# Kernel optimization log

Hardware: AMD Instinct MI355X
Metric: run time of the kernel (lower is better)

Reference implementation:

```python
import jax
import jax.numpy as jnp
from jax import lax

D_MODEL = 2048
BATCH = 8
SEQ = 4096
DEPTH = 2

CTX_LEN = 256
GRID_W = 64
N_MOD = 9
D_FF = 5632
FFN_RES_WEIGHT = 0.5
EPS = 1e-6
POS_THETA = 10000.0
CHUNK = 64

D_GLA = D_MODEL // 2
GLA_HEADS = 4
GLA_DK = D_GLA // (2 * GLA_HEADS)
GLA_DV = D_GLA // GLA_HEADS
GLA_LOWRANK = 16
GLA_TAU = 16.0
GLA_LOG_DECAY_MIN = -1.0
D_RG = D_MODEL // 2
RG_BLOCKS = 8
RG_BLOCK = D_RG // RG_BLOCKS
RG_C = 8.0
CONV_W = 4
CONV_LEFT = 2
D_ML = D_MODEL
ML_HEADS = 8
ML_DV = D_ML // ML_HEADS
ML_DK = ML_DV // 2

AB_SIZES = (GLA_HEADS * GLA_DK, GLA_HEADS * GLA_DK, D_GLA, D_GLA, 2 * GLA_LOWRANK, D_RG, D_RG)
ML_SIZES = (ML_HEADS * ML_DK, ML_HEADS * ML_DK, D_ML, D_ML, 4 * ML_HEADS)
AB_COLS = sum(AB_SIZES)
ML_COLS = sum(ML_SIZES)
N_EVEN = (DEPTH + 1) // 2
N_ODD = DEPTH // 2


def rmsnorm(x, g):
    x32 = x.astype(jnp.float32)
    y = x32 * lax.rsqrt(jnp.mean(x32 * x32, axis=-1, keepdims=True) + EPS)
    return (y * g.astype(jnp.float32)).astype(x.dtype)


def modulate(h, g, shift, scale):
    return rmsnorm(h, g) * (1.0 + scale) + shift


def add_residual(h, y, g, gate, weight):
    return h + weight * gate * rmsnorm(y, g)


def swiglu(u, w_in, w_out):
    a, b = jnp.split(u @ w_in, 2, axis=-1)
    return (jax.nn.silu(a) * b) @ w_out


def ffn_sub(h, mod, ng, w_in, w_out, slot):
    u = modulate(h, ng[2 * slot], mod[:, :, 3 * slot], mod[:, :, 3 * slot + 1])
    return add_residual(h, swiglu(u, w_in, w_out), ng[2 * slot + 1], mod[:, :, 3 * slot + 2], FFN_RES_WEIGHT)


def split_cols(t, sizes):
    idx = []
    acc = 0
    for s in sizes[:-1]:
        acc += s
        idx.append(acc)
    return jnp.split(t, idx, axis=-1)


def to_heads(t, n_heads):
    b, l, _ = t.shape
    return t.reshape(b, l, n_heads, -1).transpose(0, 2, 1, 3)


def from_heads(t):
    b, h, l, d = t.shape
    return t.transpose(0, 2, 1, 3).reshape(b, l, h * d)


def to_chunks(t):
    n = t.shape[2] // CHUNK
    return jnp.moveaxis(t.reshape(t.shape[:2] + (n, CHUNK) + t.shape[3:]), 2, 0)


def from_chunks(t):
    t = jnp.moveaxis(t, 0, 2)
    return t.reshape(t.shape[:2] + (-1,) + t.shape[4:])


def pos_embed_2d(rows, dtype):
    row = jnp.repeat(jnp.arange(rows), GRID_W)
    col = jnp.tile(jnp.arange(GRID_W), rows)
    n_freq = D_MODEL // 4
    omega = POS_THETA ** (-jnp.arange(n_freq, dtype=jnp.float32) / n_freq)

    def enc(p):
        ang = p.astype(jnp.float32)[:, None] * omega[None, :]
        return jnp.concatenate([jnp.sin(ang), jnp.cos(ang)], axis=-1)

    return jnp.concatenate([enc(row), enc(col)], axis=-1).astype(dtype)


def dwconv_centred(t, w, b):
    l = t.shape[1]
    tp = jnp.pad(t, ((0, 0), (CONV_LEFT, CONV_W - 1 - CONV_LEFT), (0, 0)))
    y = b
    for tap in range(CONV_W):
        y = y + tp[:, tap:tap + l] * w[tap]
    return y


def blockdiag(t, w):
    b, l, _ = t.shape
    return jnp.einsum('blnc,ncd->blnd', t.reshape(b, l, RG_BLOCKS, RG_BLOCK), w).reshape(b, l, -1)


def lin_combine(left, right):
    a_l, b_l = left
    a_r, b_r = right
    return a_l * a_r, a_r * b_l + b_r


def rglru_dir(xb, w_a, b_a, w_i, b_i, lam, h0):
    f32 = jnp.float32
    r = jax.nn.sigmoid(blockdiag(xb, w_a.astype(f32)) + b_a.astype(f32))
    i = jax.nn.sigmoid(blockdiag(xb, w_i.astype(f32)) + b_i.astype(f32))
    log_a = -RG_C * r * jax.nn.softplus(-lam.astype(f32))
    a = jnp.exp(log_a)
    bx = jnp.sqrt(-jnp.expm1(2.0 * log_a)) * (i * xb)
    bx = bx.at[:, 0].add(a[:, 0] * h0)
    _, h = lax.associative_scan(lin_combine, (a, bx), axis=1)
    return h


def gla_scan(q, k, v, log_a, s0, readout):
    tril = jnp.tril(jnp.ones((CHUNK, CHUNK), dtype=bool))

    def body(s, inp):
        qc, kc, vc, lc = inp
        b = jnp.cumsum(lc, axis=2)
        b_last = b[:, :, -1:, :]
        s_new = jnp.exp(b_last[:, :, 0, :, None]) * s + jnp.einsum('bhjd,bhjv->bhdv', kc * jnp.exp(b_last - b), vc)
        if not readout:
            return s_new, None
        b_ref = b[:, :, CHUNK // 2:CHUNK // 2 + 1, :]
        scores = jnp.einsum('bhid,bhjd->bhij', qc * jnp.exp(b - b_ref), kc * jnp.exp(b_ref - b))
        scores = jnp.where(tril, scores, 0.0)
        o = jnp.einsum('bhij,bhjv->bhiv', scores, vc) + jnp.einsum('bhid,bhdv->bhiv', qc * jnp.exp(b), s)
        return s_new, o

    s_fin, o = lax.scan(body, s0, (to_chunks(q), to_chunks(k), to_chunks(v), to_chunks(log_a)))
    if not readout:
        return None, s_fin
    return from_chunks(o), s_fin


def mlstm_scan(q, k, v, i_pre, log_f, state, readout):
    tril = jnp.tril(jnp.ones((CHUNK, CHUNK), dtype=bool))

    def body(carry, inp):
        cm, nm, mm = carry
        qc, kc, vc, ic, fc = inp
        b = jnp.cumsum(fc, axis=-1)
        b_last = b[..., -1]
        g = b_last[..., None] - b + ic
        m_new = jnp.maximum(b_last + mm, jnp.max(g, axis=-1))
        wk = jnp.exp(g - m_new[..., None])
        decay = jnp.exp(b_last + mm - m_new)
        c_new = decay[..., None, None] * cm + jnp.einsum('bhj,bhjd,bhjv->bhdv', wk, kc, vc)
        n_new = decay[..., None] * nm + jnp.einsum('bhj,bhjd->bhd', wk, kc)
        if not readout:
            return (c_new, n_new, m_new), None
        d_log = jnp.where(tril, b[..., :, None] - b[..., None, :] + ic[..., None, :], -jnp.inf)
        inter = b + mm[..., None]
        m_row = jnp.maximum(inter, jnp.max(d_log, axis=-1))
        w_intra = jnp.exp(d_log - m_row[..., None])
        w_inter = jnp.exp(inter - m_row)
        s = jnp.einsum('bhid,bhjd->bhij', qc, kc) * w_intra
        num = jnp.einsum('bhij,bhjv->bhiv', s, vc) + w_inter[..., None] * jnp.einsum('bhid,bhdv->bhiv', qc, cm)
        den = jnp.sum(s, axis=-1) + w_inter * jnp.einsum('bhid,bhd->bhi', qc, nm)
        h = num / jnp.maximum(jnp.abs(den), jnp.exp(-m_row))[..., None]
        return (c_new, n_new, m_new), h

    st_fin, h = lax.scan(body, state, (to_chunks(q), to_chunks(k), to_chunks(v), to_chunks(i_pre), to_chunks(log_f)))
    if not readout:
        return None, st_fin
    return from_chunks(h), st_fin


def mixer_ab(u, state, w_in, w_alpha2, b_alpha, gla_g, conv_w, conv_b, w_a, b_a, w_i, b_i, lam, w_out, readout):
    f32 = jnp.float32
    s_f0, s_b0, r_f0, r_b0 = state
    q, k, v, g, lr, xr, gr = split_cols(u @ w_in, AB_SIZES)
    qh = to_heads(q.astype(f32), GLA_HEADS) * GLA_DK ** -0.5
    kh = to_heads(k.astype(f32), GLA_HEADS)
    vh = to_heads(v.astype(f32), GLA_HEADS)
    lr_f, lr_b = jnp.split(lr.astype(f32), 2, axis=-1)

    def log_decay(lr_d, d):
        z = lr_d @ w_alpha2[d].astype(f32) + b_alpha[d].astype(f32)
        return to_heads(jnp.maximum(jax.nn.log_sigmoid(z) / GLA_TAU, GLA_LOG_DECAY_MIN), GLA_HEADS)

    o_f, s_f = gla_scan(qh, kh, vh, log_decay(lr_f, 0), s_f0, readout)
    o_b, s_b = gla_scan(jnp.flip(qh, 2), jnp.flip(kh, 2), jnp.flip(vh, 2), jnp.flip(log_decay(lr_b, 1), 2), s_b0, readout)
    xb = dwconv_centred(xr, conv_w, conv_b).astype(f32)
    h_f = rglru_dir(xb, w_a[0], b_a[0], w_i[0], b_i[0], lam[0], r_f0)
    h_b = jnp.flip(rglru_dir(jnp.flip(xb, 1), w_a[1], b_a[1], w_i[1], b_i[1], lam[1], r_b0), 1)
    new_state = (s_f, s_b, h_f[:, -1], h_b[:, 0])
    if not readout:
        return None, new_state
    o = rmsnorm(o_f + jnp.flip(o_b, 2), gla_g)
    y_gla = from_heads(o).astype(u.dtype) * jax.nn.silu(g)
    y_rg = (h_f + h_b).astype(u.dtype) * jax.nn.gelu(gr)
    return jnp.concatenate([y_gla, y_rg], axis=-1) @ w_out, new_state


def mixer_c(u, state, w_in, b_gates, norm_g_h, w_out, readout):
    f32 = jnp.float32
    st_f0, st_b0 = state
    q, k, v, o, gates = split_cols(u @ w_in, ML_SIZES)
    gates = jnp.transpose(gates.astype(f32) + b_gates.astype(f32), (0, 2, 1))
    i_f, f_f, i_b, f_b = jnp.split(gates, 4, axis=1)
    qh = to_heads(q.astype(f32), ML_HEADS) * ML_DK ** -0.5
    kh = to_heads(k.astype(f32), ML_HEADS)
    vh = to_heads(v.astype(f32), ML_HEADS)
    h_f, st_f = mlstm_scan(qh, kh, vh, i_f, jax.nn.log_sigmoid(f_f), st_f0, readout)
    h_b, st_b = mlstm_scan(jnp.flip(qh, 2), jnp.flip(kh, 2), jnp.flip(vh, 2), jnp.flip(i_b, 2),
                           jnp.flip(jax.nn.log_sigmoid(f_b), 2), st_b0, readout)
    if not readout:
        return None, (st_f, st_b)
    h = rmsnorm(h_f + jnp.flip(h_b, 2), norm_g_h)
    return (jax.nn.sigmoid(o) * from_heads(h).astype(u.dtype)) @ w_out, (st_f, st_b)


def setup_inputs(seed: int = 0) -> dict:
    key = jax.random.key(seed)
    ks = jax.random.split(key, 32)
    f32 = jnp.float32

    def nrm(k, shape, scale):
        return scale * jax.random.normal(k, shape, f32)

    s = jax.random.uniform(ks[20], (N_EVEN, 2, D_RG), f32, 0.9, 0.999) ** (1.0 / RG_C)
    rg_lambda = jnp.log(s) - jnp.log1p(-s)
    ml_b_gates = jnp.concatenate([
        nrm(ks[24], (N_ODD, ML_HEADS), 0.1), 3.0 + nrm(ks[25], (N_ODD, ML_HEADS), 0.5),
        nrm(ks[26], (N_ODD, ML_HEADS), 0.1), 3.0 + nrm(ks[27], (N_ODD, ML_HEADS), 0.5)], axis=-1)
    return {
        "x": nrm(ks[0], (BATCH, SEQ, D_MODEL), 1.0),
        "c": nrm(ks[1], (BATCH, D_MODEL), 1.0),
        "ctx": nrm(ks[2], (BATCH, CTX_LEN, D_MODEL), 1.0),
        "c_ctx": nrm(ks[3], (D_MODEL,), 1.0),
        "w_mod": nrm(ks[4], (DEPTH, D_MODEL, N_MOD * D_MODEL), 0.5 * D_MODEL ** -0.5),
        "b_mod": nrm(ks[5], (DEPTH, N_MOD * D_MODEL), 0.01),
        "norm_g": 1.0 + nrm(ks[6], (DEPTH, 6, D_MODEL), 0.05),
        "ffn1_w_in": nrm(ks[7], (DEPTH, D_MODEL, 2 * D_FF), D_MODEL ** -0.5),
        "ffn1_w_out": nrm(ks[8], (DEPTH, D_FF, D_MODEL), D_FF ** -0.5),
        "ffn2_w_in": nrm(ks[9], (DEPTH, D_MODEL, 2 * D_FF), D_MODEL ** -0.5),
        "ffn2_w_out": nrm(ks[10], (DEPTH, D_FF, D_MODEL), D_FF ** -0.5),
        "ab_w_in": nrm(ks[11], (N_EVEN, D_MODEL, AB_COLS), D_MODEL ** -0.5),
        "gla_w_alpha2": nrm(ks[12], (N_EVEN, 2, GLA_LOWRANK, GLA_HEADS * GLA_DK), GLA_LOWRANK ** -0.5),
        "gla_b_alpha": nrm(ks[13], (N_EVEN, 2, GLA_HEADS * GLA_DK), 0.01),
        "gla_norm_g": 1.0 + nrm(ks[14], (N_EVEN, GLA_DV), 0.05),
        "rg_conv_w": nrm(ks[15], (N_EVEN, CONV_W, D_RG), CONV_W ** -0.5),
        "rg_conv_b": nrm(ks[16], (N_EVEN, D_RG), 0.01),
        "rg_w_a": nrm(ks[17], (N_EVEN, 2, RG_BLOCKS, RG_BLOCK, RG_BLOCK), RG_BLOCK ** -0.5),
        "rg_b_a": nrm(ks[18], (N_EVEN, 2, D_RG), 0.01),
        "rg_w_i": nrm(ks[19], (N_EVEN, 2, RG_BLOCKS, RG_BLOCK, RG_BLOCK), RG_BLOCK ** -0.5),
        "rg_b_i": nrm(ks[21], (N_EVEN, 2, D_RG), 0.01),
        "rg_lambda": rg_lambda,
        "ab_w_out": nrm(ks[22], (N_EVEN, D_GLA + D_RG, D_MODEL), (D_GLA + D_RG) ** -0.5),
        "ml_w_in": nrm(ks[23], (N_ODD, D_MODEL, ML_COLS), D_MODEL ** -0.5),
        "ml_b_gates": ml_b_gates,
        "ml_norm_g": 1.0 + nrm(ks[28], (N_ODD, ML_DV), 0.05),
        "ml_w_out": nrm(ks[29], (N_ODD, D_ML, D_MODEL), D_ML ** -0.5),
    }


def reference(x, c, ctx, c_ctx, w_mod, b_mod, norm_g, ffn1_w_in, ffn1_w_out, ffn2_w_in, ffn2_w_out,
              ab_w_in, gla_w_alpha2, gla_b_alpha, gla_norm_g, rg_conv_w, rg_conv_b, rg_w_a, rg_b_a,
              rg_w_i, rg_b_i, rg_lambda, ab_w_out, ml_w_in, ml_b_gates, ml_norm_g, ml_w_out):
    f32 = jnp.float32
    bsz, n_lat, _ = x.shape
    ROWS = n_lat // GRID_W
    h_lat = x + pos_embed_2d(ROWS, x.dtype)[None]
    h_ctx = ctx
    gla_zero = jnp.zeros((bsz, GLA_HEADS, GLA_DK, GLA_DV), f32)
    rg_zero = jnp.zeros((bsz, D_RG), f32)
    ml_zero = (jnp.zeros((bsz, ML_HEADS, ML_DK, ML_DV), f32), jnp.zeros((bsz, ML_HEADS, ML_DK), f32),
               jnp.zeros((bsz, ML_HEADS), f32))
    for layer in range(DEPTH):
        last = layer == DEPTH - 1
        ng = norm_g[layer]
        mod_lat = (jax.nn.silu(c) @ w_mod[layer] + b_mod[layer]).reshape(bsz, 1, N_MOD, D_MODEL)
        mod_ctx = (jax.nn.silu(c_ctx) @ w_mod[layer] + b_mod[layer]).reshape(1, 1, N_MOD, D_MODEL)
        h_ctx = ffn_sub(h_ctx, mod_ctx, ng, ffn1_w_in[layer], ffn1_w_out[layer], 0)
        h_lat = ffn_sub(h_lat, mod_lat, ng, ffn1_w_in[layer], ffn1_w_out[layer], 0)
        u_ctx = modulate(h_ctx, ng[2], mod_ctx[:, :, 3], mod_ctx[:, :, 4])
        u_lat = modulate(h_lat, ng[2], mod_lat[:, :, 3], mod_lat[:, :, 4])
        j = layer // 2
        if layer % 2 == 0:
            weights = (ab_w_in[j], gla_w_alpha2[j], gla_b_alpha[j], gla_norm_g[j], rg_conv_w[j], rg_conv_b[j],
                       rg_w_a[j], rg_b_a[j], rg_w_i[j], rg_b_i[j], rg_lambda[j], ab_w_out[j])
            y_ctx, ctx_state = mixer_ab(u_ctx, (gla_zero, gla_zero, rg_zero, rg_zero), *weights, readout=not last)
            y_lat, _ = mixer_ab(u_lat, ctx_state, *weights, readout=True)
        else:
            weights = (ml_w_in[j], ml_b_gates[j], ml_norm_g[j], ml_w_out[j])
            y_ctx, ctx_state = mixer_c(u_ctx, (ml_zero, ml_zero), *weights, readout=not last)
            y_lat, _ = mixer_c(u_lat, ctx_state, *weights, readout=True)
        h_lat = add_residual(h_lat, y_lat, ng[3], mod_lat[:, :, 5], 1.0)
        h_lat = ffn_sub(h_lat, mod_lat, ng, ffn2_w_in[layer], ffn2_w_out[layer], 2)
        if not last:
            h_ctx = add_residual(h_ctx, y_ctx, ng[3], mod_ctx[:, :, 5], 1.0)
            h_ctx = ffn_sub(h_ctx, mod_ctx, ng, ffn2_w_in[layer], ffn2_w_out[layer], 2)
    return h_lat
```

## Files before the change

kernel.hip:

```cpp
#include <hip/hip_runtime.h>
#include <cstdio>
#include <cstdint>
__device__ __forceinline__ int fresh_tid() { int t = threadIdx.x; asm volatile("" : "+v"(t)); return t; }
namespace pg8 {
#define PG8_LAS __attribute__((address_space(3)))
typedef unsigned short bf16_t;
typedef short bf16x8 __attribute__((ext_vector_type(8)));
typedef float f32x4 __attribute__((ext_vector_type(4)));
typedef unsigned u32x4 __attribute__((ext_vector_type(4)));
constexpr int BM = 256, BK = 64, HALF = 128, HTB = HALF * BK * 2  , STAGE_BYTES = 8 * HTB, NXCD = 8, WGM = 8;

__host__ __device__ __forceinline__ int lds_byte(int r, int c) { const int st = (r >> 4) * 2 + (c >> 5), rr = r & 15, cc = c & 31, ob = rr * 64 + cc * 2; return st * 1024 + (ob ^ (((ob >> 9) & 1) << 5)); }
__host__ __device__ __forceinline__ void stage_rc(int b, int& R, int& C) { const int st = b / 1024, sb = b % 1024, swz = sb ^ (((sb >> 9) & 1) << 5); R = (st >> 1) * 16 + swz / 64; C = (st & 1) * 32 + (swz % 64) / 2; }
__host__ __device__ __forceinline__ int perm32(int rho) { const int n = rho >> 4, i = rho & 15; return 8 * (i >> 2) + 4 * n + (i & 3); }

struct Unit { int pm, pn, pk, koff, nt; };
struct Gemm { const bf16_t* A; const bf16_t* Bt; int M, N, K; };

struct StaticOrder {
    int nM, nN, nwg, G, c, nt, pm0;
    __host__ __device__ void init(int M, int N, int G_, int c_, int K_ = 0, int pm0_ = 0) { nM = M / BM; nN = N / BM; nwg = nM * nN; G = G_; c = c_; nt = K_ / BK; pm0 = pm0_; }
    __host__ __device__ bool next(int i, Unit& u) const {
        const long L = (long)i * G + c; if (L >= nwg) return false;
        int wgid = (int)L; { const int q = nwg / NXCD, r = nwg % NXCD, xcd = wgid % NXCD, off = wgid / NXCD; wgid = (xcd < r ? xcd * (q + 1) : r * (q + 1) + (xcd - r) * q) + off; }
        const int nig = WGM * nN, gid = wgid / nig, fm = gid * WGM, gsz = (nM - fm) < WGM ? (nM - fm) : WGM;
        u.pm = pm0 + fm + ((wgid % nig) % gsz); u.pn = (wgid % nig) / gsz; u.pk = 0; u.koff = 0; u.nt = nt; return true;
    }
    __device__ __forceinline__ void a_ready(const Unit&) const {}
    __device__ __forceinline__ void done(const Unit&) const {}
};
struct MixedOrder : StaticOrder {
    int nMs, nS, nwgS, nts;
    __host__ __device__ void init(int M, int N, int G_, int c_, int K_, int pm0_, int Ms, int nS_) { StaticOrder::init(M, N, G_, c_, K_, pm0_); nMs = Ms / BM; nS = nS_; nwgS = nMs * nN * nS; nts = K_ / BK / nS_; }
    __host__ __device__ bool next(int i, Unit& u) const {
        const long L = (long)i * G + c; if (L < nwg) return StaticOrder::next(i, u);
        const int l = (int)(L - nwg); if (l >= nwgS) return false;
        u.pk = l % nS; const int t = l / nS; u.pm = t % nMs; u.pn = t / nMs; u.koff = u.pk * nts * BK; u.nt = nts; return true;
    }
};

__device__ __forceinline__ unsigned cvt_pk_bf16(float lo, float hi) { unsigned r; asm volatile("v_cvt_pk_bf16_f32 %0, %1, %2" : "=v"(r) : "v"(lo), "v"(hi)); return r; }
__device__ __forceinline__ float silu_f(float x) { return x * __builtin_amdgcn_rcpf(1.0f + __expf(-x)); }

struct EpiF32 {
    static constexpr bool PERM = false, AFTER_DRAIN = false;
    float* C; int ldc;
    __device__ __forceinline__ void operator()(const f32x4 (&acc)[2][2][4][2], const Unit& u, int wr, int wc, int fr, int fq) const {
        const int row0 = u.pm * BM + wr * 64 + fr, col0 = u.pn * BM + wc * 32 + 4 * fq;
#pragma unroll
        for (int ai = 0; ai < 2; ++ai)
#pragma unroll
            for (int m = 0; m < 4; ++m) { float* rowp = C + (size_t)(row0 + ai * HALF + m * 16) * ldc + col0;
#pragma unroll
                for (int bj = 0; bj < 2; ++bj)
#pragma unroll
                    for (int n = 0; n < 2; ++n) *(f32x4*)(rowp + bj * HALF + n * 16) = acc[ai][bj][m][n]; }
    }
};
struct EpiY {
    static constexpr bool PERM = true, AFTER_DRAIN = false;
    bf16_t* O; int ldc; float* P; size_t split_stride; int nt_full;
    __device__ __forceinline__ void operator()(const f32x4 (&acc)[2][2][4][2], const Unit& u, int wr, int wc, int fr, int fq) const {
        const int row0 = u.pm * BM + wr * 64 + fr, col0 = u.pn * BM + wc * 32 + 8 * fq;
        if (u.nt == nt_full) {
#pragma unroll
            for (int ai = 0; ai < 2; ++ai)
#pragma unroll
                for (int m = 0; m < 4; ++m) { bf16_t* rowp = O + (size_t)(row0 + ai * HALF + m * 16) * ldc + col0;
#pragma unroll
                    for (int bj = 0; bj < 2; ++bj) { const f32x4 v0 = acc[ai][bj][m][0], v1 = acc[ai][bj][m][1];
                        u32x4 w; w.x = cvt_pk_bf16(v0[0], v0[1]); w.y = cvt_pk_bf16(v0[2], v0[3]); w.z = cvt_pk_bf16(v1[0], v1[1]); w.w = cvt_pk_bf16(v1[2], v1[3]);
                        *(u32x4*)(rowp + bj * HALF) = w; } }
        } else {
            float* Pb = P + (size_t)u.pk * split_stride;
#pragma unroll
            for (int ai = 0; ai < 2; ++ai)
#pragma unroll
                for (int m = 0; m < 4; ++m) { float* rowp = Pb + (size_t)(row0 + ai * HALF + m * 16) * ldc + col0;
#pragma unroll
                    for (int bj = 0; bj < 2; ++bj) { *(f32x4*)(rowp + bj * HALF) = acc[ai][bj][m][0]; *(f32x4*)(rowp + bj * HALF + 4) = acc[ai][bj][m][1]; } }
        }
    }
};
struct EpiSwiglu {
    static constexpr bool PERM = true, AFTER_DRAIN = false;
    bf16_t* O; int ldc;
    __device__ __forceinline__ void operator()(const f32x4 (&acc)[2][2][4][2], const Unit& u, int wr, int wc, int fr, int fq) const {
        const int row0 = u.pm * BM + wr * 64 + fr, col0 = u.pn * HALF + wc * 32 + 8 * fq;
#pragma unroll
        for (int ai = 0; ai < 2; ++ai)
#pragma unroll
            for (int m = 0; m < 4; ++m) { bf16_t* rowp = O + (size_t)(row0 + ai * HALF + m * 16) * ldc + col0;
                const f32x4 a0 = acc[ai][0][m][0], a1 = acc[ai][0][m][1], b0 = acc[ai][1][m][0], b1 = acc[ai][1][m][1];
                f32x4 v0, v1;
#pragma unroll
                for (int j = 0; j < 4; ++j) { v0[j] = silu_f(a0[j]) * b0[j]; v1[j] = silu_f(a1[j]) * b1[j]; }
                u32x4 w; w.x = cvt_pk_bf16(v0[0], v0[1]); w.y = cvt_pk_bf16(v0[2], v0[3]); w.z = cvt_pk_bf16(v1[0], v1[1]); w.w = cvt_pk_bf16(v1[2], v1[3]);
                *(u32x4*)rowp = w; }
    }
};
struct EpiProj {
    static constexpr bool PERM = true, AFTER_DRAIN = false;
    bf16_t* O; int ldc; float* gates; int gate_pn;
    __device__ __forceinline__ void operator()(const f32x4 (&acc)[2][2][4][2], const Unit& u, int wr, int wc, int fr, int fq) const {
        const int row0 = u.pm * BM + wr * 64 + fr, col0 = u.pn * BM + wc * 32 + 8 * fq;
#pragma unroll
        for (int ai = 0; ai < 2; ++ai)
#pragma unroll
            for (int m = 0; m < 4; ++m) { bf16_t* rowp = O + (size_t)(row0 + ai * HALF + m * 16) * ldc + col0;
#pragma unroll
                for (int bj = 0; bj < 2; ++bj) { const f32x4 v0 = acc[ai][bj][m][0], v1 = acc[ai][bj][m][1];
                    u32x4 w; w.x = cvt_pk_bf16(v0[0], v0[1]); w.y = cvt_pk_bf16(v0[2], v0[3]); w.z = cvt_pk_bf16(v1[0], v1[1]); w.w = cvt_pk_bf16(v1[2], v1[3]);
                    *(u32x4*)(rowp + bj * HALF) = w; } }
        if (u.pn == gate_pn && wc == 0) {
#pragma unroll
            for (int ai = 0; ai < 2; ++ai)
#pragma unroll
                for (int m = 0; m < 4; ++m) { float* gp = gates + (size_t)(row0 + ai * HALF + m * 16) * 32 + 8 * fq;
                    *(f32x4*)gp = acc[ai][0][m][0]; *(f32x4*)(gp + 4) = acc[ai][0][m][1]; }
        }
    }
};

template <class Epi, class Sched, bool ALIGN_EPI = false, bool SP2 = false>
__device__ __forceinline__ void gemm_phase(PG8_LAS unsigned char* lds, const Gemm g, const Sched& S, const Epi& E) {
    const int tid = fresh_tid(), wid = __builtin_amdgcn_readfirstlane(tid >> 6), lane = tid & 63, wr = wid >> 2, wc = wid & 3, fr = lane & 15, fq = lane >> 4;
    const int ld = g.K;
    unsigned voffA[2], voffB[2];
#pragma unroll
    for (int i = 0; i < 2; ++i) { int R, C; stage_rc(tid * 16 + i * 8192, R, C); const int Rb = Epi::PERM ? ((R & ~31) + perm32(R & 31)) : R;
        voffA[i] = (unsigned)(R * ld + C) * 2u; voffB[i] = (unsigned)(Rb * ld + C) * 2u; }
    const size_t kstep = (size_t)(BK * 2);
    const size_t hstep = (size_t)HALF * ld * 2;
    const size_t tstep = 2 * hstep;
    const unsigned ldsw = (unsigned)wid * 1024u;
    const int aoff = lds_byte(wr * 64 + fr, fq * 8), boff = lds_byte(wc * 32 + fr, fq * 8);
#define PG8_SA(b, h) (((b) * 2 + (h)) * HTB)
#define PG8_SB(b, h) ((4 + (b) * 2 + (h)) * HTB)
#define PG8_STAGE(bufoff, gbase, voff) do { _Pragma("unroll") for (int _i = 0; _i < 2; ++_i) \
        __builtin_amdgcn_global_load_lds((const unsigned*)((const char*)(gbase) + (voff)[_i]), (PG8_LAS unsigned*)(lds + (bufoff) + ldsw + _i * 8192), 16, 0, 0); } while (0)
#define PG8_LDA(dst, b, h) do { _Pragma("unroll") for (int m = 0; m < 4; ++m) _Pragma("unroll") for (int k = 0; k < 2; ++k) dst[m][k] = *(const PG8_LAS bf16x8*)(lds + PG8_SA(b, h) + aoff + m * 2048 + k * 1024); } while (0)
#define PG8_LDB(dst, b, h) do { _Pragma("unroll") for (int n = 0; n < 2; ++n) _Pragma("unroll") for (int k = 0; k < 2; ++k) dst[n][k] = *(const PG8_LAS bf16x8*)(lds + PG8_SB(b, h) + boff + n * 2048 + k * 1024); } while (0)
#define PG8_MMA(ai, bj, At, Bt) do { __builtin_amdgcn_s_setprio(1); _Pragma("unroll") for (int m = 0; m < 4; ++m) _Pragma("unroll") for (int n = 0; n < 2; ++n) _Pragma("unroll") for (int k = 0; k < 2; ++k) \
        acc[ai][bj][m][n] = __builtin_amdgcn_mfma_f32_16x16x32_bf16(Bt[n][k], At[m][k], acc[ai][bj][m][n], 0, 0, 0); __builtin_amdgcn_s_setprio(0); } while (0)
#define PG8_WAIT_V(n) asm volatile("s_waitcnt vmcnt(" #n ")" ::: "memory")
#define PG8_WAIT_L(n) asm volatile("s_waitcnt lgkmcnt(" #n ")" ::: "memory")
#define PG8_BAR __builtin_amdgcn_s_barrier()
#define PG8_SCHED __builtin_amdgcn_sched_barrier(0)
    Unit cur, nxt; int ui = 0;
    if (!S.next(0, cur)) return;
    int nt = cur.nt;
    f32x4 acc[2][2][4][2];
#pragma unroll
    for (int a = 0; a < 2; ++a)
#pragma unroll
        for (int b = 0; b < 2; ++b)
#pragma unroll
            for (int m = 0; m < 4; ++m)
#pragma unroll
                for (int n = 0; n < 2; ++n) acc[a][b][m][n] = (f32x4){0.f, 0.f, 0.f, 0.f};
    bf16x8 At[4][2], B0[2][2], B1[2][2];
    const char* cA = (const char*)g.A + (size_t)cur.pm * tstep + (size_t)cur.koff * 2; const char* cB = (const char*)g.Bt + (size_t)cur.pn * tstep + (size_t)cur.koff * 2;
    S.a_ready(cur);
    if constexpr (SP2) {
        PG8_STAGE(PG8_SB(0, 0), cB, voffB); PG8_STAGE(PG8_SB(0, 1), cB + hstep, voffB); PG8_STAGE(PG8_SA(0, 0), cA, voffA); PG8_STAGE(PG8_SA(0, 1), cA + hstep, voffA);
        if (wr == 1) PG8_BAR;
        PG8_WAIT_V(2); PG8_BAR;
        PG8_STAGE(PG8_SB(1, 0), cB + kstep, voffB); PG8_STAGE(PG8_SA(1, 0), cA + kstep, voffA); PG8_STAGE(PG8_SB(1, 1), cB + hstep + kstep, voffB);
        PG8_WAIT_V(6); PG8_BAR;
    } else {
        PG8_STAGE(PG8_SB(0, 0), cB, voffB); PG8_STAGE(PG8_SA(0, 0), cA, voffA); PG8_STAGE(PG8_SB(0, 1), cB + hstep, voffB); PG8_STAGE(PG8_SA(0, 1), cA + hstep, voffA);
        if (wr == 1) PG8_BAR;
        PG8_WAIT_V(4); PG8_BAR;
        PG8_STAGE(PG8_SB(1, 0), cB + kstep, voffB); PG8_STAGE(PG8_SA(1, 0), cA + kstep, voffA); PG8_STAGE(PG8_SB(1, 1), cB + hstep + kstep, voffB);
        PG8_WAIT_V(6); PG8_BAR;
    }
    for (;;) {
        const bool has_next = S.next(ui + 1, nxt);
        const char* nA = has_next ? (const char*)g.A + (size_t)nxt.pm * tstep + (size_t)nxt.koff * 2 : cA; const char* nB = has_next ? (const char*)g.Bt + (size_t)nxt.pn * tstep + (size_t)nxt.koff * 2 : cB;
        for (int t = 0; t < nt; t += 2) {
            const bool last = (t == nt - 2);
            const char* a1 = cA + (size_t)(t + 1) * kstep;
            const char* a2 = last ? nA : cA + (size_t)(t + 2) * kstep; const char* b2 = last ? nB : cB + (size_t)(t + 2) * kstep;
            const char* a3 = a2 + kstep; const char* b3 = b2 + kstep;
            if (last && has_next) S.a_ready(nxt);
            if constexpr (SP2) {
            PG8_LDB(B0, 0, 0); PG8_LDB(B1, 0, 1); PG8_SCHED; PG8_LDA(At, 0, 0); PG8_STAGE(PG8_SA(1, 1), a1 + hstep, voffA);
            PG8_WAIT_V(8); PG8_WAIT_L(0); PG8_BAR; PG8_MMA(0, 0, At, B0); PG8_MMA(0, 1, At, B1); PG8_BAR; PG8_SCHED;
            PG8_LDA(At, 0, 1); PG8_STAGE(PG8_SB(0, 0), b2, voffB); PG8_STAGE(PG8_SB(0, 1), b2 + hstep, voffB); PG8_STAGE(PG8_SA(0, 0), a2, voffA);
            PG8_WAIT_V(8); PG8_WAIT_L(0); PG8_BAR; PG8_MMA(1, 0, At, B0); PG8_MMA(1, 1, At, B1); PG8_BAR; PG8_SCHED;
            PG8_LDB(B0, 1, 0); PG8_LDB(B1, 1, 1); PG8_SCHED; PG8_LDA(At, 1, 0); PG8_STAGE(PG8_SA(0, 1), a2 + hstep, voffA);
            PG8_WAIT_V(8); PG8_WAIT_L(0); PG8_BAR; PG8_MMA(0, 0, At, B0); PG8_MMA(0, 1, At, B1); PG8_BAR; PG8_SCHED;
            PG8_LDA(At, 1, 1); PG8_STAGE(PG8_SB(1, 0), b3, voffB); PG8_STAGE(PG8_SB(1, 1), b3 + hstep, voffB); PG8_STAGE(PG8_SA(1, 0), a3, voffA);
            PG8_WAIT_V(8); PG8_WAIT_L(0); PG8_BAR; PG8_MMA(1, 0, At, B0); PG8_MMA(1, 1, At, B1); PG8_BAR; PG8_SCHED;
            } else {
            PG8_LDB(B0, 0, 0); PG8_SCHED; PG8_LDA(At, 0, 0); PG8_STAGE(PG8_SA(1, 1), a1 + hstep, voffA);
            PG8_WAIT_L(8); PG8_BAR; PG8_WAIT_L(0); PG8_MMA(0, 0, At, B0); PG8_BAR; PG8_SCHED;
            PG8_LDB(B1, 0, 1); PG8_STAGE(PG8_SB(0, 0), b2, voffB);
            PG8_BAR; PG8_WAIT_L(0); PG8_MMA(0, 1, At, B1); PG8_BAR;
            PG8_LDA(At, 0, 1); PG8_STAGE(PG8_SA(0, 0), a2, voffA);
            PG8_BAR; PG8_WAIT_L(0); PG8_MMA(1, 0, At, B0); PG8_BAR; PG8_SCHED;
            PG8_STAGE(PG8_SB(0, 1), b2 + hstep, voffB);
            PG8_WAIT_V(6); PG8_BAR; PG8_MMA(1, 1, At, B1); PG8_BAR;
            PG8_LDB(B0, 1, 0); PG8_SCHED; PG8_LDA(At, 1, 0); PG8_STAGE(PG8_SA(0, 1), a2 + hstep, voffA);
            PG8_WAIT_L(8); PG8_BAR; PG8_WAIT_L(0); PG8_MMA(0, 0, At, B0); PG8_BAR; PG8_SCHED;
            PG8_LDB(B1, 1, 1); PG8_STAGE(PG8_SB(1, 0), b3, voffB);
            PG8_BAR; PG8_WAIT_L(0); PG8_MMA(0, 1, At, B1); PG8_BAR;
            PG8_LDA(At, 1, 1); PG8_STAGE(PG8_SA(1, 0), a3, voffA);
            PG8_BAR; PG8_WAIT_L(0); PG8_MMA(1, 0, At, B0); PG8_BAR; PG8_SCHED;
            PG8_STAGE(PG8_SB(1, 1), b3 + hstep, voffB);
            PG8_WAIT_V(6); PG8_BAR; PG8_MMA(1, 1, At, B1); PG8_BAR;
            }
        }
        if constexpr (ALIGN_EPI) { if (wr == 0) PG8_BAR; }
        if constexpr (!Epi::AFTER_DRAIN) { E(acc, cur, wr, wc, fr, fq); S.done(cur); }
        if (!has_next) break;
#pragma unroll
        for (int a = 0; a < 2; ++a)
#pragma unroll
            for (int b = 0; b < 2; ++b)
#pragma unroll
                for (int m = 0; m < 4; ++m)
#pragma unroll
                    for (int n = 0; n < 2; ++n) acc[a][b][m][n] = (f32x4){0.f, 0.f, 0.f, 0.f};
        cur = nxt; cA = nA; cB = nB; ++ui; nt = cur.nt;
        if constexpr (ALIGN_EPI) { if (wr == 1) PG8_BAR; }
    }
    PG8_WAIT_V(0);
    if constexpr (!ALIGN_EPI) { if (wr == 0) PG8_BAR; }
    PG8_BAR;
    if constexpr (Epi::AFTER_DRAIN) { E.fused(acc, cur, wr, wc, fr, fq, lds, wid, lane); S.done(cur); }
#undef PG8_SA
#undef PG8_SB
#undef PG8_STAGE
#undef PG8_LDA
#undef PG8_LDB
#undef PG8_MMA
#undef PG8_WAIT_V
#undef PG8_WAIT_L
#undef PG8_BAR
#undef PG8_SCHED
}
}

#ifndef PG8_SP2
#define PG8_SP2 true
#endif
#ifndef PG8_ALIGN
#define PG8_ALIGN true
#endif

constexpr int NWAVES = 8;
constexpr int D = 2048, NB = 8, SEQ = 4096, CTXL = 256, DFF = 5632, NMOD = 9;
constexpr int MC = NB * CTXL;
constexpr int MLAT = NB * SEQ;
constexpr int M = MC + MLAT;
constexpr int NP0 = 5376, NP1 = 6400;
constexpr int NCH = (CTXL + SEQ) / 64;
constexpr float EPS = 1e-6f;
constexpr float QSCALE = 0.08838834764831845f;

constexpr size_t MiB = 1u << 20;
constexpr size_t WS_CTL = 0, CTL_ZERO_BYTES = 1 * MiB;
constexpr size_t WS_MOD = 1 * MiB;
constexpr size_t WS_GATES = 3 * MiB;
constexpr size_t WS_WRG = 8 * MiB;
constexpr size_t WS_PE = 9 * MiB;
constexpr size_t WS_HCTX = 10 * MiB;
constexpr size_t WS_W = 26 * MiB;
constexpr size_t W_F1I = WS_W, W_F1O = W_F1I + 44 * MiB, W_F2I = W_F1O + 22 * MiB, W_F2O = W_F2I + 44 * MiB, W_MI = W_F2O + 22 * MiB, W_MO = W_MI + 25 * MiB;
constexpr size_t WS_U = 192 * MiB;
constexpr size_t WS_Y = 328 * MiB;
constexpr size_t WS_BIG = 600 * MiB;
constexpr size_t WS_YC = 1025 * MiB;
constexpr size_t WS_END = 1089 * MiB;
static_assert(W_MO + 8 * MiB <= WS_U && WS_U + (size_t)M * D * 2 <= WS_Y && WS_Y + (size_t)M * D * 4 <= WS_BIG && WS_BIG + (size_t)M * NP1 * 2 <= WS_YC && WS_YC + (size_t)4 * MC * D * 4 <= WS_END, "ws map");
constexpr int CW_BAR = 4096;

constexpr int SCR_BYTES = 151552;
constexpr int LDSCTL_OFF = SCR_BYTES;
constexpr int LDS_BYTES = 155648;

#define GAS __attribute__((address_space(1)))
#define LAS __attribute__((address_space(3)))
typedef unsigned short bf16;
typedef float f32x4 __attribute__((ext_vector_type(4)));
typedef float f32x2 __attribute__((ext_vector_type(2)));
typedef short bf16x8 __attribute__((ext_vector_type(8)));
typedef short bf16x4 __attribute__((ext_vector_type(4)));
typedef unsigned u32x4 __attribute__((ext_vector_type(4)));
typedef unsigned u32x2 __attribute__((ext_vector_type(2)));
#define LDS_WAIT() asm volatile("s_waitcnt lgkmcnt(0)" ::: "memory")
__device__ __forceinline__ unsigned f2bf(float f) { unsigned u = __builtin_bit_cast(unsigned, f); return (u + 0x7fffu + ((u >> 16) & 1u)) >> 16; }
__device__ __forceinline__ unsigned pk2(float lo, float hi) { return pg8::cvt_pk_bf16(lo, hi); }
__device__ __forceinline__ float bflo(unsigned w) { return __uint_as_float(w << 16); }
__device__ __forceinline__ float bfhi(unsigned w) { return __uint_as_float(w & 0xffff0000u); }
__device__ __forceinline__ float wave_sum(float v) {
#pragma unroll
    for (int o = 1; o < 64; o <<= 1) v += __shfl_xor(v, o);
    return v;
}
__device__ __forceinline__ float sigmoid_f(float x) { return __builtin_amdgcn_rcpf(1.0f + __expf(-x)); }
__device__ __forceinline__ float silu_f(float x) { return x * sigmoid_f(x); }
__device__ __forceinline__ float logsig_f(float z) { return fminf(z, 0.f) - __logf(1.0f + __expf(-fabsf(z))); }
__device__ __forceinline__ float gelu_tanh_f(float x) { const float u = 0.7978845608028654f * (x + 0.044715f * x * x * x); const float t = 1.0f - 2.0f * __builtin_amdgcn_rcpf(1.0f + __expf(2.0f * u)); return 0.5f * x * (1.0f + t); }

#define XB_TMO      128
#define XB_XCNT(j)  (256  + 64 * (j))
#define XB_XSUB(j)  (1280 + 64 * (j))
#define XB_XGEN(j)  (2304 + 64 * (j))
#define XB_TOP      3328
#define XB_TOPGEN   3392
#define XCD_BAR_WORDS 3456
#define XB_SPIN_CAP (1u << 18)

__device__ __forceinline__ unsigned xb_ld(unsigned* p)              { return __hip_atomic_load(p, __ATOMIC_RELAXED, __HIP_MEMORY_SCOPE_AGENT); }
__device__ __forceinline__ unsigned xb_add(unsigned* p, unsigned v) { return __hip_atomic_fetch_add(p, v, __ATOMIC_RELAXED, __HIP_MEMORY_SCOPE_AGENT); }
__device__ __forceinline__ unsigned xb_xcc_id() { return (unsigned)__builtin_amdgcn_s_getreg((3 << 11) | 20) & 0xFu; }
#define XB_SPIN(cond, bar) do { unsigned _sp = 0; while (cond) { __builtin_amdgcn_s_sleep(1); \
    if ((++_sp & 255u) == 0u) { if (xb_ld(&(bar)[XB_TMO])) break; if (_sp > XB_SPIN_CAP) { atomicAdd(&(bar)[XB_TMO], 1u); break; } } } } while (0)

struct XcdBarrier {
    unsigned* bar; unsigned x;
    volatile LAS unsigned* st;
};

__device__ __forceinline__ XcdBarrier xcd_barrier_post(unsigned* bar, volatile LAS unsigned* st) {
    XcdBarrier b; b.bar = bar; b.x = xb_xcc_id(); b.st = st;
    if (threadIdx.x == 0) (void)xb_add(&bar[XB_XCNT(b.x)], 1u);
    return b;
}
__device__ __forceinline__ void xcd_barrier_complete(unsigned* bar, unsigned x, unsigned& nloc, unsigned& nx) {
    const unsigned G = gridDim.x * gridDim.y * gridDim.z;
    unsigned sum, cnt, mine, sp = 0u;
    for (;;) {
        sum = 0u; cnt = 0u; mine = 0u;
#pragma unroll
        for (unsigned j = 0; j < 16; ++j) { const unsigned c = xb_ld(&bar[XB_XCNT(j)]); sum += c; cnt += (c > 0u) ? 1u : 0u; mine = (j == x) ? c : mine; }
        if (sum == G) break;
        __builtin_amdgcn_s_sleep(1);
        if ((++sp & 255u) == 0u) { if (xb_ld(&bar[XB_TMO])) break; if (sp > XB_SPIN_CAP) { atomicAdd(&bar[XB_TMO], 1u); break; } }
    }
    nloc = mine > 0u ? mine : 1u; nx = cnt > 0u ? cnt : 1u;
}

__device__ __forceinline__ void xcd_barrier(const XcdBarrier& b) {
    asm volatile("s_waitcnt vmcnt(0)" ::: "memory");
    __syncthreads();
    if (threadIdx.x == 0) {
        unsigned* bar = b.bar;
        __builtin_amdgcn_s_waitcnt(0);
        unsigned nloc = b.st[0], nx = b.st[1];
        if (nloc == 0u) { xcd_barrier_complete(bar, b.x, nloc, nx); b.st[0] = nloc; b.st[1] = nx; }
        const unsigned old = xb_add(&bar[XB_XSUB(b.x)], 1u);
        const unsigned gen = old / nloc;
        if (old + 1u == (gen + 1u) * nloc) {
            __builtin_amdgcn_fence(__ATOMIC_RELEASE, "agent");
            asm volatile("s_waitcnt vmcnt(0)" ::: "memory");
            const unsigned og = xb_add(&bar[XB_TOP], 1u);
            const unsigned tg = og / nx;
            if (og + 1u == (tg + 1u) * nx) xb_add(&bar[XB_TOPGEN], 1u);
            else XB_SPIN(xb_ld(&bar[XB_TOPGEN]) == tg, bar);
            __builtin_amdgcn_fence(__ATOMIC_ACQUIRE, "agent");
            xb_add(&bar[XB_XGEN(b.x)], 1u);
            asm volatile("s_waitcnt vmcnt(0)" ::: "memory");
        } else {
            XB_SPIN(xb_ld(&bar[XB_XGEN(b.x)]) == gen, bar);
            __builtin_amdgcn_fence(__ATOMIC_ACQUIRE, "agent");
            asm volatile("s_waitcnt vmcnt(0)" ::: "memory");
        }
    }
    __syncthreads();
}

struct Args { const float* in[27]; float* out; unsigned char* ws; int ph_lo, ph_hi; };
struct Frame {
    LAS unsigned char* lds;
    int G, wg, NGW;
    float* out; unsigned char* ws;
    const Args& A;
};
enum { I_X = 0, I_C, I_CTX, I_CCTX, I_WMOD, I_BMOD, I_NORMG, I_F1WI, I_F1WO, I_F2WI, I_F2WO, I_ABWI, I_WALPHA2, I_BALPHA, I_GLANG, I_CONVW, I_CONVB, I_RGWA, I_RGBA, I_RGWI, I_RGBI, I_LAM, I_ABWO, I_MLWI, I_MLBG, I_MLNG, I_MLWO };

__device__ __forceinline__ void pre_mod(Frame& F) {
    const int tid_ = fresh_tid(); const int lane_ = tid_ & 63, wave_ = __builtin_amdgcn_readfirstlane(tid_ >> 6), gw_ = F.wg * NWAVES + wave_; (void)lane_; (void)gw_;
    LAS float* sc = (LAS float*)F.lds;
    LAS float* red = (LAS float*)(F.lds + 9 * 2048 * 4);
    for (int i = tid_; i < 9 * 2048; i += 512) { const int bb = i >> 11, k = i & 2047; const float v = bb < 8 ? F.A.in[I_C][bb * 2048 + k] : F.A.in[I_CCTX][k]; sc[i] = v * (1.0f / (1.0f + expf(-v))); }
    __syncthreads();
    float* MOD = (float*)(F.ws + WS_MOD);
    const int q = tid_ & 15, kg = tid_ >> 4;
    for (int item = F.wg; item < 2 * 288; item += F.G) {
        const int layer = item / 288, col0 = (item % 288) * 64;
        const float* wp = F.A.in[I_WMOD] + ((size_t)layer * 2048 + (size_t)kg * 64) * 18432 + col0 + 4 * q;
        f32x4 acc[9];
#pragma unroll
        for (int bb = 0; bb < 9; ++bb) acc[bb] = (f32x4){0.f, 0.f, 0.f, 0.f};
#pragma unroll 4
        for (int kk = 0; kk < 64; ++kk) {
            const f32x4 w = *(const f32x4*)(wp + (size_t)kk * 18432);
#pragma unroll
            for (int bb = 0; bb < 9; ++bb) acc[bb] += w * sc[bb * 2048 + kg * 64 + kk];
        }
#pragma unroll
        for (int bb = 0; bb < 9; ++bb)
#pragma unroll
            for (int e = 0; e < 4; ++e) { float v = acc[bb][e]; v += __shfl_xor(v, 16); v += __shfl_xor(v, 32); acc[bb][e] = v; }
        __syncthreads();
        if (lane_ < 16) {
#pragma unroll
            for (int bb = 0; bb < 9; ++bb) *(LAS f32x4*)(red + (wave_ * 9 + bb) * 64 + 4 * q) = acc[bb];
        }
        __syncthreads();
        for (int t = tid_; t < 9 * 64; t += 512) { const int bb = t >> 6, ci = t & 63; float s = F.A.in[I_BMOD][layer * 18432 + col0 + ci];
#pragma unroll
            for (int w = 0; w < 8; ++w) s += red[(w * 9 + bb) * 64 + ci];
            MOD[((size_t)layer * 9 + bb) * 18432 + col0 + ci] = s; }
    }
    __syncthreads();
}
__device__ __forceinline__ void pre_pe(Frame& F) {
    const int tid_ = fresh_tid(); const int lane_ = tid_ & 63, wave_ = __builtin_amdgcn_readfirstlane(tid_ >> 6), gw_ = F.wg * NWAVES + wave_; (void)lane_; (void)gw_;
    float* PE = (float*)(F.ws + WS_PE);
    for (int i = F.wg * 512 + tid_; i < 64 * 512; i += F.G * 512) {
        const int p = i >> 9, f = i & 511;
        const float om = (float)exp2(-(double)f * (13.287712379549449 / 512.0));
        const float angf = (float)p * om; const double x = (double)angf;
        const double kf = rint(x * 0.6366197723675814);
        double r = fma(-kf, 1.5707963267948966, x); r = fma(-kf, 6.123233995736766e-17, r);
        const int k = ((int)kf) & 3; const double r2 = r * r;
        const double sp = r * (1.0 + r2 * (-1.0 / 6.0 + r2 * (1.0 / 120.0 + r2 * (-1.0 / 5040.0 + r2 * (1.0 / 362880.0 + r2 * (-1.0 / 39916800.0 + r2 * (1.0 / 6227020800.0)))))));
        const double cp = 1.0 + r2 * (-0.5 + r2 * (1.0 / 24.0 + r2 * (-1.0 / 720.0 + r2 * (1.0 / 40320.0 + r2 * (-1.0 / 3628800.0 + r2 * (1.0 / 479001600.0))))));
        const double s = (k == 0) ? sp : (k == 1) ? cp : (k == 2) ? -sp : -cp;
        const double c = (k == 0) ? cp : (k == 1) ? -sp : (k == 2) ? -cp : sp;
        PE[p * 1024 + f] = (float)s; PE[p * 1024 + 512 + f] = (float)c;
    }
}
template <int MAP> __device__ __forceinline__ int cvt_row(int n) {
    if (MAP == 1) return n < DFF ? ((n >> 7) << 8) + (n & 127) : (((n - DFF) >> 7) << 8) + 128 + ((n - DFF) & 127);
    if (MAP == 2) return n < 3072 ? n : (n < 3104 ? n + 2048 : n - 32);
    return n;
}
template <int MAP> __device__ __forceinline__ void cvt_item(const float* W, int K, int N, bf16* WT, LAS float* scr, int item, int lane) {
    const int nblk = N / 32, kb = item / nblk, nb = item % nblk, k0 = 64 * kb, n0 = 32 * nb;
#pragma unroll 8
    for (int i = 0; i < 32; ++i) { const int kk = 2 * i + (lane >> 5); scr[kk * 33 + (lane & 31)] = W[(size_t)(k0 + kk) * N + n0 + (lane & 31)]; }
    LDS_WAIT(); asm volatile("" ::: "memory");
    const int c = lane & 7;
#pragma unroll
    for (int j = 0; j < 4; ++j) { const int n = (lane >> 3) + 8 * j; const LAS float* s = scr + (8 * c) * 33 + n;
        u32x4 o; o.x = pk2(s[0 * 33], s[1 * 33]); o.y = pk2(s[2 * 33], s[3 * 33]); o.z = pk2(s[4 * 33], s[5 * 33]); o.w = pk2(s[6 * 33], s[7 * 33]);
        *(u32x4*)(WT + (size_t)cvt_row<MAP>(n0 + n) * K + k0 + 8 * c) = o; }
    LDS_WAIT(); asm volatile("" ::: "memory");
}
template <int LAYER> __device__ __forceinline__ void cvt_layer(Frame& F) {
    const int tid_ = fresh_tid(); const int lane_ = tid_ & 63, wave_ = __builtin_amdgcn_readfirstlane(tid_ >> 6), gw_ = F.wg * NWAVES + wave_; (void)lane_; (void)gw_;
    LAS float* scr = (LAS float*)(F.lds + wave_ * 16384);
    constexpr int I0 = 32 * 352, I1 = 88 * 64, I4 = LAYER == 0 ? 32 * 161 : 32 * 193, I5 = 32 * 64, I6 = LAYER == 0 ? 256 : 0;
    constexpr int NITEMS = 2 * I0 + 2 * I1 + I4 + I5 + I6;
    const float* f1i = F.A.in[I_F1WI] + (size_t)LAYER * D * 2 * DFF; const float* f1o = F.A.in[I_F1WO] + (size_t)LAYER * DFF * D;
    const float* f2i = F.A.in[I_F2WI] + (size_t)LAYER * D * 2 * DFF; const float* f2o = F.A.in[I_F2WO] + (size_t)LAYER * DFF * D;
    for (int it = gw_; it < NITEMS; it += F.NGW) {
        int r = it;
        if (r < I0) { cvt_item<1>(f1i, D, 2 * DFF, (bf16*)(F.ws + W_F1I), scr, r, lane_); continue; } r -= I0;
        if (r < I1) { cvt_item<0>(f1o, DFF, D, (bf16*)(F.ws + W_F1O), scr, r, lane_); continue; } r -= I1;
        if (r < I0) { cvt_item<1>(f2i, D, 2 * DFF, (bf16*)(F.ws + W_F2I), scr, r, lane_); continue; } r -= I0;
        if (r < I1) { cvt_item<0>(f2o, DFF, D, (bf16*)(F.ws + W_F2O), scr, r, lane_); continue; } r -= I1;
        if (r < I4) { if (LAYER == 0) cvt_item<2>(F.A.in[I_ABWI], D, 5152, (bf16*)(F.ws + W_MI), scr, r, lane_); else cvt_item<0>(F.A.in[I_MLWI], D, 6176, (bf16*)(F.ws + W_MI), scr, r, lane_); continue; } r -= I4;
        if (r < I5) { cvt_item<0>(LAYER == 0 ? F.A.in[I_ABWO] : F.A.in[I_MLWO], D, D, (bf16*)(F.ws + W_MO), scr, r, lane_); continue; } r -= I5;
        if (LAYER == 0) { const int mi = r >> 3, sub = r & 7, dir = mi >> 4, mat = (mi >> 3) & 1, n = mi & 7;
            const float* src = (mat ? F.A.in[I_RGWI] : F.A.in[I_RGWA]) + (size_t)(dir * 8 + n) * 128 * 128;
            cvt_item<0>(src, 128, 128, (bf16*)(F.ws + WS_WRG) + (size_t)mi * 128 * 128, scr, sub, lane_); }
    }
    constexpr int PR0 = LAYER == 0 ? 5152 : 6176, PR1 = LAYER == 0 ? NP0 : NP1;
    u32x4* z = (u32x4*)((bf16*)(F.ws + W_MI) + (size_t)PR0 * D);
    for (int i = F.wg * 512 + tid_; i < (PR1 - PR0) * D / 8; i += F.G * 512) z[i] = (u32x4){0u, 0u, 0u, 0u};
}

__device__ __forceinline__ float* hrow(Frame& F, int r) { return r < MC ? (float*)(F.ws + WS_HCTX) + (size_t)r * D : F.out + (size_t)(r - MC) * D; }
template <bool INIT, bool HAS_Y, bool HAS_U>
__device__ __forceinline__ void nrm_rows(Frame& F, int row_lo, int row_hi, float wgt, const float* gpost, const float* mod_g, int gate_slot,
                                         const float* gpre, const float* mod_u, int shift_slot, int scale_slot) {
    const int tid_ = fresh_tid(); const int lane_ = tid_ & 63, wave_ = __builtin_amdgcn_readfirstlane(tid_ >> 6);
    constexpr int R = 8;
    const bf16* Yb = (const bf16*)(F.ws + WS_Y); bf16* U = (bf16*)(F.ws + WS_U); const float* PE = (const float*)(F.ws + WS_PE);
    LAS float* PS = (LAS float*)F.lds;
    const int col = 256 * wave_ + 4 * lane_;
    const int nblk = (row_hi - row_lo) / R;
    int cur_bb = -1;
    f32x4 gp = (f32x4){0.f, 0.f, 0.f, 0.f}, gt = gp, gn = gp, sh = gp, sc = gp;
    if (HAS_Y) gp = *(const f32x4*)(gpost + col);
    if (HAS_U) gn = *(const f32x4*)(gpre + col);
    __syncthreads();
    for (int blk = F.wg; blk < nblk; blk += F.G) {
        const int r0 = row_lo + blk * R;
        const int bb = r0 < MC ? 8 : (r0 - MC) >> 12;
        if (bb != cur_bb) { cur_bb = bb;
            if (HAS_Y) gt = *(const f32x4*)(mod_g + ((size_t)bb * 9 + gate_slot) * D + col);
            if (HAS_U) { sh = *(const f32x4*)(mod_u + ((size_t)bb * 9 + shift_slot) * D + col); sc = *(const f32x4*)(mod_u + ((size_t)bb * 9 + scale_slot) * D + col) + 1.0f; } }
        f32x4 hv[R];
#pragma unroll
        for (int i = 0; i < R; ++i) { const int r = r0 + i;
            if (INIT) {
                if (r < MC) hv[i] = *(const f32x4*)(F.A.in[I_CTX] + (size_t)r * D + col);
                else { const int t = (r - MC) & (SEQ - 1), prow = t >> 6, pcol = t & 63;
                    const f32x4 xv = *(const f32x4*)(F.A.in[I_X] + (size_t)(r - MC) * D + col);
                    const f32x4 pv = col < 1024 ? *(const f32x4*)(PE + prow * 1024 + col) : *(const f32x4*)(PE + pcol * 1024 + col - 1024);
                    hv[i] = xv + pv; }
            } else hv[i] = *(const f32x4*)(hrow(F, r) + col);
        }
        if (HAS_Y) {
            f32x4 yv[R];
#pragma unroll
            for (int i = 0; i < R; ++i) {
                if (r0 < MC) { const float* yc = (const float*)(F.ws + WS_YC) + (size_t)(r0 + i) * D + col;
                    yv[i] = (*(const f32x4*)yc + *(const f32x4*)(yc + (size_t)MC * D)) + (*(const f32x4*)(yc + (size_t)2 * MC * D) + *(const f32x4*)(yc + (size_t)3 * MC * D)); }
                else { const u32x2 w = *(const u32x2*)(Yb + (size_t)(r0 + i) * D + col); yv[i] = (f32x4){bflo(w.x), bfhi(w.x), bflo(w.y), bfhi(w.y)}; } }
#pragma unroll
            for (int i = 0; i < R; ++i) { const float ss = wave_sum((yv[i].x * yv[i].x + yv[i].y * yv[i].y) + (yv[i].z * yv[i].z + yv[i].w * yv[i].w)); if (lane_ == 0) PS[i * 8 + wave_] = ss; }
            asm volatile("s_waitcnt lgkmcnt(0)" ::: "memory"); __builtin_amdgcn_s_barrier(); asm volatile("" ::: "memory");
#pragma unroll
            for (int i = 0; i < R; ++i) { const f32x4 p0 = *(const LAS f32x4*)(PS + i * 8), p1 = *(const LAS f32x4*)(PS + i * 8 + 4);
                const float tot = ((p0.x + p0.y) + (p0.z + p0.w)) + ((p1.x + p1.y) + (p1.z + p1.w));
                const float r1 = rsqrtf(tot * (1.0f / D) + EPS) * wgt;
                hv[i] = hv[i] + gt * (yv[i] * r1 * gp); }
        }
        if (INIT || HAS_Y) {
#pragma unroll
            for (int i = 0; i < R; ++i) *(f32x4*)(hrow(F, r0 + i) + col) = hv[i];
        }
        if (HAS_U) {
#pragma unroll
            for (int i = 0; i < R; ++i) { const float ss = wave_sum((hv[i].x * hv[i].x + hv[i].y * hv[i].y) + (hv[i].z * hv[i].z + hv[i].w * hv[i].w)); if (lane_ == 0) PS[64 + i * 8 + wave_] = ss; }
            asm volatile("s_waitcnt lgkmcnt(0)" ::: "memory"); __builtin_amdgcn_s_barrier(); asm volatile("" ::: "memory");
#pragma unroll
            for (int i = 0; i < R; ++i) { const f32x4 p0 = *(const LAS f32x4*)(PS + 64 + i * 8), p1 = *(const LAS f32x4*)(PS + 64 + i * 8 + 4);
                const float tot = ((p0.x + p0.y) + (p0.z + p0.w)) + ((p1.x + p1.y) + (p1.z + p1.w));
                const float r2 = rsqrtf(tot * (1.0f / D) + EPS);
                const f32x4 u = (hv[i] * r2 * gn) * sc + sh;
                u32x2 w; w.x = pk2(u.x, u.y); w.y = pk2(u.z, u.w);
                *(u32x2*)(U + (size_t)(r0 + i) * D + col) = w; }
        }
        if (!HAS_Y || !HAS_U) { asm volatile("s_waitcnt lgkmcnt(0)" ::: "memory"); __builtin_amdgcn_s_barrier(); asm volatile("" ::: "memory"); }
    }
    __syncthreads();
}

__device__ __forceinline__ void unpack8(const u32x4 v, float (&f)[8]) { f[0] = bflo(v.x); f[1] = bfhi(v.x); f[2] = bflo(v.y); f[3] = bfhi(v.y); f[4] = bflo(v.z); f[5] = bfhi(v.z); f[6] = bflo(v.w); f[7] = bfhi(v.w); }
__device__ __forceinline__ u32x4 pack8(const float (&f)[8]) { u32x4 o; o.x = pk2(f[0], f[1]); o.y = pk2(f[2], f[3]); o.z = pk2(f[4], f[5]); o.w = pk2(f[6], f[7]); return o; }
__device__ __forceinline__ void comb0_rows(Frame& F, int row_lo, int row_hi) {
    const int tid_ = fresh_tid(); const int lane_ = tid_ & 63, wave_ = __builtin_amdgcn_readfirstlane(tid_ >> 6), gw_ = F.wg * NWAVES + wave_; (void)lane_; (void)gw_;
    const bf16* OFb = (const bf16*)(F.ws + WS_Y); const bf16* OBb = OFb + (size_t)M * 1024; const bf16* HFb = OBb + (size_t)M * 1024; const bf16* HBb = HFb + (size_t)M * 1024;
    const bf16* P = (const bf16*)(F.ws + WS_BIG); bf16* U = (bf16*)(F.ws + WS_U); const float* gg = F.A.in[I_GLANG];
    const int e0 = 16 * lane_;
    for (int r = row_lo + gw_; r < row_hi; r += F.NGW) {
#pragma unroll
        for (int part = 0; part < 2; ++part) {
            const bf16* fa = (part ? HFb : OFb) + (size_t)r * 1024 + e0; const bf16* fb = (part ? HBb : OBb) + (size_t)r * 1024 + e0;
            const bf16* gp = P + (size_t)r * NP0 + (part ? 4096 : 2048) + e0;
            float a[2][8], b8[8], g[2][8];
            unpack8(*(const u32x4*)fa, a[0]); unpack8(*(const u32x4*)(fa + 8), a[1]);
            unpack8(*(const u32x4*)fb, b8);
#pragma unroll
            for (int e = 0; e < 8; ++e) a[0][e] += b8[e];
            unpack8(*(const u32x4*)(fb + 8), b8);
#pragma unroll
            for (int e = 0; e < 8; ++e) a[1][e] += b8[e];
            unpack8(*(const u32x4*)gp, g[0]); unpack8(*(const u32x4*)(gp + 8), g[1]);
            float o[2][8];
            if (part == 0) {
                float ss = 0.f;
#pragma unroll
                for (int c = 0; c < 2; ++c)
#pragma unroll
                    for (int e = 0; e < 8; ++e) ss += a[c][e] * a[c][e];
                ss += __shfl_xor(ss, 1); ss += __shfl_xor(ss, 2); ss += __shfl_xor(ss, 4); ss += __shfl_xor(ss, 8);
                const float rr = rsqrtf(ss * (1.0f / 256.0f) + EPS);
#pragma unroll
                for (int c = 0; c < 2; ++c)
#pragma unroll
                    for (int e = 0; e < 8; ++e) o[c][e] = a[c][e] * rr * gg[(e0 & 255) + 8 * c + e] * silu_f(g[c][e]);
            } else {
#pragma unroll
                for (int c = 0; c < 2; ++c)
#pragma unroll
                    for (int e = 0; e < 8; ++e) o[c][e] = a[c][e] * gelu_tanh_f(g[c][e]);
            }
            bf16* up = U + (size_t)r * D + part * 1024 + e0;
            *(u32x4*)up = pack8(o[0]); *(u32x4*)(up + 8) = pack8(o[1]);
        }
    }
}
__device__ __forceinline__ void comb1_rows(Frame& F, int row_lo, int row_hi) {
    const int tid_ = fresh_tid(); const int lane_ = tid_ & 63, wave_ = __builtin_amdgcn_readfirstlane(tid_ >> 6), gw_ = F.wg * NWAVES + wave_; (void)lane_; (void)gw_;
    const bf16* HFb = (const bf16*)(F.ws + WS_Y); const bf16* HBb = HFb + (size_t)M * D;
    const bf16* P = (const bf16*)(F.ws + WS_BIG); bf16* U = (bf16*)(F.ws + WS_U); const float* gg = F.A.in[I_MLNG];
    const int e0 = 32 * lane_;
    for (int r = row_lo + gw_; r < row_hi; r += F.NGW) {
        float a[32]; float ss = 0.f;
#pragma unroll
        for (int c = 0; c < 4; ++c) { float x8[8], y8[8]; unpack8(*(const u32x4*)(HFb + (size_t)r * D + e0 + 8 * c), x8); unpack8(*(const u32x4*)(HBb + (size_t)r * D + e0 + 8 * c), y8);
#pragma unroll
            for (int e = 0; e < 8; ++e) { a[8 * c + e] = x8[e] + y8[e]; ss += a[8 * c + e] * a[8 * c + e]; } }
        ss += __shfl_xor(ss, 1); ss += __shfl_xor(ss, 2); ss += __shfl_xor(ss, 4);
        const float rr = rsqrtf(ss * (1.0f / 256.0f) + EPS);
#pragma unroll
        for (int c = 0; c < 4; ++c) { float g8[8], o8[8]; unpack8(*(const u32x4*)(P + (size_t)r * NP1 + 4096 + e0 + 8 * c), g8);
#pragma unroll
            for (int e = 0; e < 8; ++e) o8[e] = a[8 * c + e] * rr * gg[((e0 + 8 * c) & 255) + e] * sigmoid_f(g8[e]);
            *(u32x4*)(U + (size_t)r * D + e0 + 8 * c) = pack8(o8); }
    }
}

#define WG_BAR() do { asm volatile("s_waitcnt lgkmcnt(0)" ::: "memory"); __builtin_amdgcn_s_barrier(); asm volatile("" ::: "memory"); } while (0)
__device__ __forceinline__ int chunk_rlo(int b, int dir, int c) {
    return c < 4 ? b * CTXL + (dir ? (CTXL - 64 - 64 * c) : 64 * c) : MC + b * SEQ + (dir ? (SEQ - 64 - 64 * (c - 4)) : 64 * (c - 4));
}
__device__ __forceinline__ bf16x8 tr_frag(LAS unsigned char* tile, int pitch, int k0, int c0, int lane) {
    const int g = lane >> 4, q = (lane & 15) >> 2, p = lane & 3;
    LAS unsigned char* a0 = tile + (k0 + 8 * g + q) * pitch + (c0 + 4 * p) * 2;
    const bf16x4 lo = __builtin_amdgcn_ds_read_tr16_b64_v4i16((LAS bf16x4*)a0);
    const bf16x4 hi = __builtin_amdgcn_ds_read_tr16_b64_v4i16((LAS bf16x4*)(a0 + 4 * pitch));
    return __builtin_shufflevector(lo, hi, 0, 1, 2, 3, 4, 5, 6, 7);
}
__device__ __forceinline__ u32x4 scale8(const u32x4 v, float s) {
    u32x4 o; o.x = pk2(bflo(v.x) * s, bfhi(v.x) * s); o.y = pk2(bflo(v.y) * s, bfhi(v.y) * s); o.z = pk2(bflo(v.z) * s, bfhi(v.z) * s); o.w = pk2(bflo(v.w) * s, bfhi(v.w) * s); return o;
}
__device__ __forceinline__ float wave_incl_sum(float x, int lane) {
#pragma unroll
    for (int o = 1; o < 64; o <<= 1) { const float t = __shfl_up(x, o); if (lane >= o) x += t; }
    return x;
}
__device__ __forceinline__ float wave_incl_max(float x, int lane) {
#pragma unroll
    for (int o = 1; o < 64; o <<= 1) { const float t = __shfl_up(x, o); if (lane >= o) x = fmaxf(x, t); }
    return x;
}

template <int MODE>
__device__ __forceinline__ void chain_scan(LAS unsigned char* lds,
        const bf16* __restrict__ proj, const int NP, const int qcol, const int kcol, const int vcol,
        const float* __restrict__ gates, const int gcol, const int b, const int dir,
        bf16* __restrict__ outb, const int out_ld, const int ocol, const bool ctx_out,
        const float* __restrict__ w2, const float* __restrict__ ba, const float bias_i, const float bias_f) {
    const int tid = fresh_tid(); const int lane = tid & 63, wave = __builtin_amdgcn_readfirstlane(tid >> 6);
    constexpr int NVB = MODE ? 9 : 8;
    constexpr int PQ = 272, PV = 304, PP = 144;
    constexpr int O_QS = 0, O_KS = 17408, O_QH = 34816, O_KH = 52224, O_VS = 69632, O_PS = 89088, O_SB = 98304, O_SM = 137472;
    LAS float* LR = (LAS float*)(lds + O_SM);
    LAS float* TOT = (LAS float*)(lds + O_SM + 4096);
    LAS float* FIRST = (LAS float*)(lds + O_SM + 8192);
    LAS float* DEC = (LAS float*)(lds + O_SM + 8704);
    LAS float* A_ = (LAS float*)(lds + O_SM);
    LAS float* MI = A_ + 64; LAS float* WI = A_ + 128; LAS float* WK = A_ + 192; LAS float* MR = A_ + 256; LAS float* DEN = A_ + 320; LAS float* DECS = A_ + 384;
    const int fr = lane & 15, fq = lane >> 4;

    __syncthreads();
    for (int i = tid; i < (9216 + 39168) / 16; i += 512) *(LAS u32x4*)(lds + O_PS + 16 * i) = (u32x4){0u, 0u, 0u, 0u};
    if (MODE) { if (tid < 64) { *(LAS u32x4*)(lds + O_VS + tid * PV + 256) = (u32x4){0x3F80u, 0u, 0u, 0u}; *(LAS u32x4*)(lds + O_VS + tid * PV + 272) = (u32x4){0u, 0u, 0u, 0u}; } }
    f32x4 S[NVB];
#pragma unroll
    for (int v = 0; v < NVB; ++v) S[v] = (f32x4){0.f, 0.f, 0.f, 0.f};
    float mst = 0.f;
    const int dp = tid & 63, d0 = 2 * dp, jg = wave;
    f32x2 w2r[16]; f32x2 bar = (f32x2){0.f, 0.f};
    if (MODE == 0) {
#pragma unroll
        for (int r = 0; r < 16; ++r) w2r[r] = *(const f32x2*)(w2 + r * 512 + d0);
        bar = *(const f32x2*)(ba + d0);
    }
    const int sj0 = tid >> 4, sj1 = (tid + 512) >> 4, sch = tid & 15;
    u32x4 pq[2], pk[2], pv[2]; f32x2 plr = (f32x2){0.f, 0.f}; float pgi = 0.f, pgf = 0.f;
#define CH_PREFETCH(cc) do { const int rl_ = chunk_rlo(b, dir, (cc)); \
        { const int row_ = dir ? rl_ + 63 - sj0 : rl_ + sj0; const bf16* rp_ = proj + (size_t)row_ * NP + 8 * sch; pq[0] = *(const u32x4*)(rp_ + qcol); pk[0] = *(const u32x4*)(rp_ + kcol); pv[0] = *(const u32x4*)(rp_ + vcol); } \
        { const int row_ = dir ? rl_ + 63 - sj1 : rl_ + sj1; const bf16* rp_ = proj + (size_t)row_ * NP + 8 * sch; pq[1] = *(const u32x4*)(rp_ + qcol); pk[1] = *(const u32x4*)(rp_ + kcol); pv[1] = *(const u32x4*)(rp_ + vcol); } \
        if (MODE == 0) { const int j_ = 8 * wave + (lane >> 3); const int row_ = dir ? rl_ + 63 - j_ : rl_ + j_; plr = *(const f32x2*)(gates + (size_t)row_ * 32 + gcol + 2 * (lane & 7)); } \
        else { if (wave == 0) { const int row_ = dir ? rl_ + 63 - lane : rl_ + lane; pgi = gates[(size_t)row_ * 32 + gcol]; pgf = gates[(size_t)row_ * 32 + gcol + 8]; } } } while (0)
    CH_PREFETCH(0);
    for (int c = 0; c < NCH; ++c) {
        const int rl = chunk_rlo(b, dir, c);
        *(LAS u32x4*)(lds + O_QS + sj0 * PQ + 16 * sch) = pq[0]; *(LAS u32x4*)(lds + O_QS + sj1 * PQ + 16 * sch) = pq[1];
        *(LAS u32x4*)(lds + O_KS + sj0 * PQ + 16 * sch) = pk[0]; *(LAS u32x4*)(lds + O_KS + sj1 * PQ + 16 * sch) = pk[1];
        *(LAS u32x4*)(lds + O_VS + sj0 * PV + 16 * sch) = pv[0]; *(LAS u32x4*)(lds + O_VS + sj1 * PV + 16 * sch) = pv[1];
        const f32x2 lrc = plr; const float gi = pgi, gf = pgf;
        if (c + 1 < NCH) CH_PREFETCH(c + 1);
        WG_BAR();
        if (MODE == 0) {
            f32x2 cs[8]; f32x2 run = (f32x2){0.f, 0.f};
#pragma unroll
            for (int jj = 0; jj < 8; ++jj) {
                f32x2 z = bar;
#pragma unroll
                for (int r2 = 0; r2 < 8; ++r2) { const float l0 = __int_as_float(__builtin_amdgcn_readlane(__float_as_int(lrc.x), 8 * jj + r2)), l1 = __int_as_float(__builtin_amdgcn_readlane(__float_as_int(lrc.y), 8 * jj + r2));
                    z += w2r[2 * r2] * l0; z += w2r[2 * r2 + 1] * l1; }
                f32x2 la; la.x = fmaxf(logsig_f(z.x) * (1.0f / 16.0f), -1.0f); la.y = fmaxf(logsig_f(z.y) * (1.0f / 16.0f), -1.0f);
                run += la; cs[jj] = run;
            }
            *(LAS f32x2*)(TOT + jg * 128 + d0) = run;
            if (jg == 4) *(LAS f32x2*)(FIRST + d0) = cs[0];
            WG_BAR();
            f32x2 pre = (f32x2){0.f, 0.f}, bref = (f32x2){0.f, 0.f}, blast = (f32x2){0.f, 0.f};
#pragma unroll
            for (int g = 0; g < 8; ++g) { const f32x2 t = *(const LAS f32x2*)(TOT + g * 128 + d0); if (g < jg) pre += t; if (g < 4) bref += t; blast += t; }
            bref += *(const LAS f32x2*)(FIRST + d0);
            f32x2 e1, e2; e1.x = __expf(bref.x); e1.y = __expf(bref.y); e2.x = __expf(blast.x - bref.x); e2.y = __expf(blast.y - bref.y);
            unsigned qw[8], kw[8];
#pragma unroll
            for (int jj = 0; jj < 8; ++jj) { const int j = 8 * jg + jj; qw[jj] = *(const LAS unsigned*)(lds + O_QS + j * PQ + 4 * dp); kw[jj] = *(const LAS unsigned*)(lds + O_KS + j * PQ + 4 * dp); }
#pragma unroll
            for (int jj = 0; jj < 8; ++jj) {
                const int j = 8 * jg + jj; const f32x2 bb = pre + cs[jj];
                f32x2 ef, er; ef.x = __expf(bb.x - bref.x); ef.y = __expf(bb.y - bref.y); er.x = __builtin_amdgcn_rcpf(ef.x); er.y = __builtin_amdgcn_rcpf(ef.y);
                f32x2 qv, kv; qv.x = bflo(qw[jj]) * QSCALE; qv.y = bfhi(qw[jj]) * QSCALE; kv.x = bflo(kw[jj]); kv.y = bfhi(kw[jj]);
                const f32x2 qt = qv * ef, kt = kv * er, qh = qt * e1, kh = kt * e2;
                *(LAS unsigned*)(lds + O_QS + j * PQ + 4 * dp) = pk2(qt.x, qt.y);
                *(LAS unsigned*)(lds + O_QH + j * PQ + 4 * dp) = pk2(qh.x, qh.y);
                *(LAS unsigned*)(lds + O_KS + j * PQ + 4 * dp) = pk2(kt.x, kt.y);
                *(LAS unsigned*)(lds + O_KH + j * PQ + 4 * dp) = pk2(kh.x, kh.y);
            }
            if (jg == 0) { f32x2 dv; dv.x = __expf(blast.x); dv.y = __expf(blast.y); *(LAS f32x2*)(DEC + d0) = dv; }
        } else {
            if (wave == 0) {
                const float ipre = gi + bias_i, lf = logsig_f(gf + bias_f);
                const float bsum = wave_incl_sum(lf, lane);
                const float a = ipre - bsum;
                const float cm = wave_incl_max(a, lane);
                const float Mi = fmaxf(mst, cm);
                const float blast = __shfl(bsum, 63), M63 = __shfl(Mi, 63);
                A_[lane] = a; MI[lane] = Mi; WI[lane] = __expf(mst - Mi) * QSCALE; WK[lane] = __expf(a - M63); MR[lane] = __expf(-(bsum + Mi));
                if (lane == 0) DECS[0] = __expf(mst - M63);
                mst = blast + M63;
            }
            WG_BAR();
            { const float wi0 = WI[sj0], wi1 = WI[sj1], wk0 = WK[sj0], wk1 = WK[sj1];
              *(LAS u32x4*)(lds + O_QH + sj0 * PQ + 16 * sch) = scale8(*(const LAS u32x4*)(lds + O_QS + sj0 * PQ + 16 * sch), wi0);
              *(LAS u32x4*)(lds + O_QH + sj1 * PQ + 16 * sch) = scale8(*(const LAS u32x4*)(lds + O_QS + sj1 * PQ + 16 * sch), wi1);
              *(LAS u32x4*)(lds + O_KH + sj0 * PQ + 16 * sch) = scale8(*(const LAS u32x4*)(lds + O_KS + sj0 * PQ + 16 * sch), wk0);
              *(LAS u32x4*)(lds + O_KH + sj1 * PQ + 16 * sch) = scale8(*(const LAS u32x4*)(lds + O_KS + sj1 * PQ + 16 * sch), wk1); }
        }
        WG_BAR();
        for (int tix = wave; tix < 10; tix += 8) {
            const int ib = tix >= 6 ? 3 : (tix >= 3 ? 2 : (tix >= 1 ? 1 : 0)); const int jb = tix - ib * (ib + 1) / 2;
            f32x4 acc = (f32x4){0.f, 0.f, 0.f, 0.f};
            bf16x8 Ak[4], Bq[4];
#pragma unroll
            for (int ks = 0; ks < 4; ++ks) { Ak[ks] = *(const LAS bf16x8*)(lds + O_KS + (16 * jb + fr) * PQ + (32 * ks + 8 * fq) * 2); Bq[ks] = *(const LAS bf16x8*)(lds + O_QS + (16 * ib + fr) * PQ + (32 * ks + 8 * fq) * 2); }
#pragma unroll
            for (int ks = 0; ks < 4; ++ks) acc = __builtin_amdgcn_mfma_f32_16x16x32_bf16(Ak[ks], Bq[ks], acc, 0, 0, 0);
            const int i = 16 * ib + fr, j0 = 16 * jb + 4 * fq;
            float w[4];
            if (MODE) { const float Mi = MI[i];
#pragma unroll
                for (int r = 0; r < 4; ++r) w[r] = (j0 + r <= i) ? acc[r] * QSCALE * __expf(A_[j0 + r] - Mi) : 0.f;
            } else {
#pragma unroll
                for (int r = 0; r < 4; ++r) w[r] = (j0 + r <= i) ? acc[r] : 0.f;
            }
            u32x2 pw; pw.x = pk2(w[0], w[1]); pw.y = pk2(w[2], w[3]);
            *(LAS u32x2*)(lds + O_PS + i * PP + j0 * 2) = pw;
        }
        WG_BAR();
        const int ib = wave & 3, vb0 = (wave >> 2) * 4, irow = 16 * ib + fr;
        f32x4 ao[5];
#pragma unroll
        for (int v = 0; v < 5; ++v) ao[v] = (f32x4){0.f, 0.f, 0.f, 0.f};
        {
            bf16x8 Bp[2], Av[2][5];
#pragma unroll
            for (int ks = 0; ks < 2; ++ks) { Bp[ks] = *(const LAS bf16x8*)(lds + O_PS + irow * PP + (32 * ks + 8 * fq) * 2);
#pragma unroll
                for (int v = 0; v < 4; ++v) Av[ks][v] = tr_frag(lds + O_VS, PV, 32 * ks, 16 * (vb0 + v), lane);
                if (MODE) Av[ks][4] = tr_frag(lds + O_VS, PV, 32 * ks, 128, lane); }
#pragma unroll
            for (int ks = 0; ks < 2; ++ks) {
#pragma unroll
                for (int v = 0; v < 4; ++v) ao[v] = __builtin_amdgcn_mfma_f32_16x16x32_bf16(Av[ks][v], Bp[ks], ao[v], 0, 0, 0);
                if (MODE) { if (wave < 4) ao[4] = __builtin_amdgcn_mfma_f32_16x16x32_bf16(Av[ks][4], Bp[ks], ao[4], 0, 0, 0); } }
        }
#pragma unroll
        for (int kh = 0; kh < 2; ++kh) {
            bf16x8 Bq[2], As[2][5];
#pragma unroll
            for (int k2 = 0; k2 < 2; ++k2) { const int ks = 2 * kh + k2; Bq[k2] = *(const LAS bf16x8*)(lds + O_QH + irow * PQ + (32 * ks + 8 * fq) * 2);
#pragma unroll
                for (int v = 0; v < 4; ++v) As[k2][v] = *(const LAS bf16x8*)(lds + O_SB + (16 * (vb0 + v) + fr) * PQ + (32 * ks + 8 * fq) * 2);
                if (MODE) As[k2][4] = *(const LAS bf16x8*)(lds + O_SB + (128 + fr) * PQ + (32 * ks + 8 * fq) * 2); }
#pragma unroll
            for (int k2 = 0; k2 < 2; ++k2) {
#pragma unroll
                for (int v = 0; v < 4; ++v) ao[v] = __builtin_amdgcn_mfma_f32_16x16x32_bf16(As[k2][v], Bq[k2], ao[v], 0, 0, 0);
                if (MODE) { if (wave < 4) ao[4] = __builtin_amdgcn_mfma_f32_16x16x32_bf16(As[k2][4], Bq[k2], ao[4], 0, 0, 0); } }
        }
        const int db = wave;
        if (MODE == 0) { const f32x4 dec = *(const LAS f32x4*)(DEC + 16 * db + 4 * fq);
#pragma unroll
            for (int v = 0; v < NVB; ++v) S[v] = S[v] * dec;
        } else { const float dsc = DECS[0];
#pragma unroll
            for (int v = 0; v < NVB; ++v) S[v] = S[v] * dsc;
        }
#pragma unroll
        for (int ks = 0; ks < 2; ++ks) {
            const bf16x8 A = tr_frag(lds + O_KH, PQ, 32 * ks, 16 * db, lane);
#pragma unroll
            for (int v = 0; v < NVB; ++v) { const bf16x8 B = tr_frag(lds + O_VS, PV, 32 * ks, 16 * v, lane); S[v] = __builtin_amdgcn_mfma_f32_16x16x32_bf16(A, B, S[v], 0, 0, 0); }
        }
        if (MODE) { if (wave < 4 && lane < 16) DEN[16 * ib + lane] = ao[4][0]; }
        WG_BAR();
        if (ctx_out || c >= 4) {
            const int row = dir ? rl + 63 - irow : rl + irow;
            float sc = 1.0f;
            if (MODE) sc = 1.0f / fmaxf(fabsf(DEN[irow]), MR[irow]);
            bf16* op = outb + (size_t)row * out_ld + ocol + 16 * vb0 + 4 * fq;
#pragma unroll
            for (int v = 0; v < 4; ++v) { u32x2 w; w.x = pk2(ao[v][0] * sc, ao[v][1] * sc); w.y = pk2(ao[v][2] * sc, ao[v][3] * sc); *(u32x2*)(op + 16 * v) = w; }
        }
#pragma unroll
        for (int v = 0; v < NVB; ++v) { u32x2 w; w.x = pk2(S[v][0], S[v][1]); w.y = pk2(S[v][2], S[v][3]); *(LAS u32x2*)(lds + O_SB + (16 * v + fr) * PQ + (16 * db + 4 * fq) * 2) = w; }
    }
#undef CH_PREFETCH
    __syncthreads();
}

__device__ __forceinline__ void rg_chain(LAS unsigned char* lds,
        const bf16* __restrict__ proj, const int b, const int n, const int dir, const bf16* __restrict__ wrg,
        const float* __restrict__ lam, const float* __restrict__ b_a, const float* __restrict__ b_i, const float* __restrict__ conv_w, const float* __restrict__ conv_b,
        bf16* __restrict__ hout) {
    const int tid = fresh_tid(); const int lane = tid & 63, wave = __builtin_amdgcn_readfirstlane(tid >> 6);
    constexpr int O_XR = 0, O_XBF = 17408, O_XBH = 51200, O_AA = 68608, O_BX = 102400, O_CW = 136192;
    constexpr int PXF = 528, PXH = 272;
    const int fr = lane & 15, fq = lane >> 4;
    LAS float* CW = (LAS float*)(lds + O_CW);
    __syncthreads();
    for (int i = tid; i < 5 * 128; i += 512) CW[i] = i < 512 ? conv_w[(i >> 7) * 1024 + 128 * n + (i & 127)] : conv_b[128 * n + (i - 512)];
    bf16x8 Afr[2][4];
#pragma unroll
    for (int mat = 0; mat < 2; ++mat)
#pragma unroll
        for (int ks = 0; ks < 4; ++ks) Afr[mat][ks] = *(const bf16x8*)(wrg + ((size_t)((dir * 2 + mat) * 8 + n) * 128 + 16 * wave + fr) * 128 + 32 * ks + 8 * fq);
    f32x4 c8, bav, biv;
#pragma unroll
    for (int r = 0; r < 4; ++r) { const int ch = 128 * n + 16 * wave + 4 * fq + r; const float l = lam[dir * 1024 + ch];
        c8[r] = -8.0f * (fmaxf(-l, 0.f) + log1pf(expf(-fabsf(l)))); bav[r] = b_a[dir * 1024 + ch]; biv[r] = b_i[dir * 1024 + ch]; }
    float hst = 0.f;
    const int ch2 = tid & 63, tg = tid >> 6;
    u32x4 px[3];
#define RG_PREFETCH(cc) do { const int c_ = (cc); const int L_ = c_ < 4 ? CTXL : SEQ, cs_ = c_ < 4 ? c_ : c_ - 4, base_ = c_ < 4 ? b * CTXL : MC + b * SEQ; \
        const int t0_ = dir ? L_ - 64 * (cs_ + 1) : 64 * cs_; \
        _Pragma("unroll") for (int e_ = 0; e_ < 3; ++e_) { const int id_ = tid + 512 * e_, rr_ = id_ >> 4, tt_ = t0_ - 2 + rr_; \
            px[e_] = (rr_ < 67 && tt_ >= 0 && tt_ < L_) ? *(const u32x4*)(proj + (size_t)(base_ + tt_) * NP0 + 3072 + 128 * n + 8 * (id_ & 15)) : (u32x4){0u, 0u, 0u, 0u}; } } while (0)
    RG_PREFETCH(0);
    for (int c = 0; c < NCH; ++c) {
        const int L = c < 4 ? CTXL : SEQ, cs = c < 4 ? c : c - 4, base = c < 4 ? b * CTXL : MC + b * SEQ;
        const int t0 = dir ? L - 64 * (cs + 1) : 64 * cs;
#pragma unroll
        for (int e = 0; e < 3; ++e) { const int id = tid + 512 * e, rr = id >> 4; if (rr < 68) *(LAS u32x4*)(lds + O_XR + rr * 256 + 16 * (id & 15)) = px[e]; }
        if (c + 1 < NCH) RG_PREFETCH(c + 1);
        WG_BAR();
        {
            const f32x2 w0 = *(const LAS f32x2*)(CW + 0 * 128 + 2 * ch2), w1 = *(const LAS f32x2*)(CW + 1 * 128 + 2 * ch2), w2_ = *(const LAS f32x2*)(CW + 2 * 128 + 2 * ch2), w3 = *(const LAS f32x2*)(CW + 3 * 128 + 2 * ch2), cb = *(const LAS f32x2*)(CW + 512 + 2 * ch2);
            f32x2 xw[11];
#pragma unroll
            for (int rr = 0; rr < 11; ++rr) { const unsigned u = *(const LAS unsigned*)(lds + O_XR + (8 * tg + rr) * 256 + 4 * ch2); xw[rr].x = bflo(u); xw[rr].y = bfhi(u); }
#pragma unroll
            for (int jj = 0; jj < 8; ++jj) {
                f32x2 y = cb; y += xw[jj] * w0; y += xw[jj + 1] * w1; y += xw[jj + 2] * w2_; y += xw[jj + 3] * w3;
                *(LAS f32x2*)(lds + O_XBF + (8 * tg + jj) * PXF + 8 * ch2) = y;
                *(LAS unsigned*)(lds + O_XBH + (8 * tg + jj) * PXH + 4 * ch2) = pk2(y.x, y.y);
            }
        }
        WG_BAR();
#pragma unroll
        for (int tb = 0; tb < 4; ++tb) {
            f32x4 ga = (f32x4){0.f, 0.f, 0.f, 0.f}, gi = (f32x4){0.f, 0.f, 0.f, 0.f};
            bf16x8 Bx[4];
#pragma unroll
            for (int ks = 0; ks < 4; ++ks) Bx[ks] = *(const LAS bf16x8*)(lds + O_XBH + (16 * tb + fr) * PXH + (32 * ks + 8 * fq) * 2);
#pragma unroll
            for (int ks = 0; ks < 4; ++ks) { ga = __builtin_amdgcn_mfma_f32_16x16x32_bf16(Afr[0][ks], Bx[ks], ga, 0, 0, 0); gi = __builtin_amdgcn_mfma_f32_16x16x32_bf16(Afr[1][ks], Bx[ks], gi, 0, 0, 0); }
            const int t = 16 * tb + fr;
            const f32x4 xb = *(const LAS f32x4*)(lds + O_XBF + t * PXF + (16 * wave + 4 * fq) * 4);
            f32x4 av, bx;
#pragma unroll
            for (int r = 0; r < 4; ++r) { const float rg = sigmoid_f(ga[r] + bav[r]), ig = sigmoid_f(gi[r] + biv[r]); const float la = c8[r] * rg;
                av[r] = __expf(la); bx[r] = sqrtf(-expm1f(2.0f * la)) * (ig * xb[r]); }
            *(LAS f32x4*)(lds + O_AA + t * PXF + (16 * wave + 4 * fq) * 4) = av;
            *(LAS f32x4*)(lds + O_BX + t * PXF + (16 * wave + 4 * fq) * 4) = bx;
        }
        WG_BAR();
        if (tid < 128) {
            bf16* hp = hout + (size_t)(base + t0) * 1024 + 128 * n + tid;
            for (int s8 = 0; s8 < 64; s8 += 8) {
                float av8[8], bx8[8];
#pragma unroll
                for (int e = 0; e < 8; ++e) { const int jj = dir ? 63 - (s8 + e) : s8 + e; av8[e] = *(const LAS float*)(lds + O_AA + jj * PXF + 4 * tid); bx8[e] = *(const LAS float*)(lds + O_BX + jj * PXF + 4 * tid); }
#pragma unroll
                for (int e = 0; e < 8; ++e) { const int jj = dir ? 63 - (s8 + e) : s8 + e; hst = av8[e] * hst + bx8[e]; hp[(size_t)jj * 1024] = (bf16)f2bf(hst); }
            }
        }
    }
#undef RG_PREFETCH
    __syncthreads();
}

#ifndef MK_REP_SCAN
#define MK_REP_SCAN 1
#endif
#ifndef MK_LAST_PHASE
#define MK_LAST_PHASE 24
#endif
constexpr int NPH = 24;
__global__ void __launch_bounds__(NWAVES * 64, 2) mk_fwd(Args args) {
    extern __shared__ __attribute__((aligned(16))) unsigned char lds_raw[];
    Frame F{(LAS unsigned char*)lds_raw, (int)gridDim.x, (int)blockIdx.x, (int)gridDim.x * NWAVES, args.out, args.ws, args};
    volatile LAS unsigned* MISC = (volatile LAS unsigned*)(F.lds + LDSCTL_OFF);
    for (int u = threadIdx.x; u < (LDS_BYTES - LDSCTL_OFF) / 4; u += NWAVES * 64) ((LAS unsigned*)(F.lds + LDSCTL_OFF))[u] = 0u;
    __syncthreads();
    const int lo = args.ph_lo, hi = args.ph_hi;
    const bool multi = (hi - lo) > 1;
    XcdBarrier bar; bar.bar = (unsigned*)(F.ws + WS_CTL) + CW_BAR; bar.x = 0; bar.st = nullptr;
    if (multi) bar = xcd_barrier_post((unsigned*)(F.ws + WS_CTL) + CW_BAR, MISC + 8);
#ifndef MK_REP_GEMM
#define MK_REP_GEMM 1
#endif
#ifndef MK_REP_SCAN
#define MK_REP_SCAN 1
#endif
#ifndef MK_REP_COMB
#define MK_REP_COMB 1
#endif
#ifndef MK_OFFMASK
#define MK_OFFMASK 0x7FF
#endif
#ifndef MK_PREMASK
#define MK_PREMASK 3
#endif
#define IN(k) (lo <= (k) && (k) < hi)
#define INL(o) (((MK_OFFMASK >> (o)) & 1) && IN(pb + (o)))
#define SEAM(k) do { if (IN(k) && IN((k) + 1)) xcd_barrier(bar); } while (0)
    float* MOD = (float*)(F.ws + WS_MOD);
    bf16* U = (bf16*)(F.ws + WS_U); bf16* Yb = (bf16*)(F.ws + WS_Y); float* Y = (float*)(F.ws + WS_Y); float* YC = (float*)(F.ws + WS_YC); bf16* BIG = (bf16*)(F.ws + WS_BIG); float* GATES = (float*)(F.ws + WS_GATES);

    if ((MK_PREMASK & 1) && IN(0)) { pre_mod(F); pre_pe(F); cvt_layer<0>(F); }
    SEAM(0);
    if ((MK_PREMASK & 2) && IN(1)) nrm_rows<true, false, true>(F, 0, M, 0.f, nullptr, nullptr, 0, F.A.in[I_NORMG], MOD, 0, 1);
    SEAM(1);
    for (int layer = 0; layer < 2; ++layer) {
        const int pb = 2 + 11 * layer; const bool last = layer == 1;
        const float* ng = F.A.in[I_NORMG] + (size_t)layer * 6 * D; const float* modl = MOD + (size_t)layer * 9 * 18432;
        const int NP = layer == 0 ? NP0 : NP1;
        const int rlo2 = last ? MC : 0;
        if (INL(0)) { pg8::Gemm g{U, (const bf16*)(F.ws + W_F1I), M, 2 * DFF, D}; pg8::StaticOrder S; S.init(M, 2 * DFF, F.G, F.wg, D); pg8::EpiSwiglu E{BIG, DFF};
            for (int rep_ = 0; rep_ < MK_REP_GEMM; ++rep_) pg8::gemm_phase<pg8::EpiSwiglu, pg8::StaticOrder, PG8_ALIGN, PG8_SP2>(F.lds, g, S, E); }
        SEAM(pb + 0);
        if (INL(1)) {
            pg8::Gemm g{BIG, (const bf16*)(F.ws + W_F1O), M, D, DFF}; pg8::MixedOrder S; S.init(MLAT, D, F.G, F.wg, DFF, MC / 256, true ? MC : 0, 4);
            pg8::EpiY E{Yb, D, YC, (size_t)MC * D, DFF / 64};
            for (int rep_ = 0; rep_ < MK_REP_GEMM; ++rep_) pg8::gemm_phase<pg8::EpiY, pg8::MixedOrder, PG8_ALIGN, PG8_SP2>(F.lds, g, S, E);
        }
        SEAM(pb + 1);
        if (INL(2)) nrm_rows<false, true, true>(F, 0, M, 0.5f, ng + 1 * D, modl, 2, ng + 2 * D, modl, 3, 4);
        SEAM(pb + 2);
        if (INL(3)) { pg8::Gemm g{U, (const bf16*)(F.ws + W_MI), M, NP, D}; pg8::StaticOrder S; S.init(M, NP, F.G, F.wg, D); pg8::EpiProj E{BIG, NP, GATES, NP / 256 - 1};
            for (int rep_ = 0; rep_ < MK_REP_GEMM; ++rep_) pg8::gemm_phase<pg8::EpiProj, pg8::StaticOrder, PG8_ALIGN, PG8_SP2>(F.lds, g, S, E); }
        SEAM(pb + 3);
        if (INL(4)) {
            if (layer == 0) {
                bf16* OFb = (bf16*)Y; bf16* OBb = OFb + (size_t)M * 1024; bf16* HFb = OBb + (size_t)M * 1024; bf16* HBb = HFb + (size_t)M * 1024;
                for (int item = F.wg; item < 256 * MK_REP_SCAN; item += F.G) {
                    if ((item & 255) < 128) {
#ifndef MK_NO_GLA
                        const int ci = (item & 255) >> 1, vh = item & 1, b = ci >> 3, h = (ci >> 1) & 3, dir = ci & 1;
                        chain_scan<0>(F.lds, BIG, NP0, h * 128, 512 + h * 128, 1024 + h * 256 + vh * 128, GATES, dir * 16, b, dir,
                                      dir ? OBb : OFb, 1024, h * 256 + vh * 128, true, F.A.in[I_WALPHA2] + (size_t)dir * 16 * 512 + h * 128, F.A.in[I_BALPHA] + dir * 512 + h * 128, 0.f, 0.f);
#endif
                    } else {
#ifndef MK_NO_RG
                        const int ri = (item & 255) - 128, b = ri >> 4, n = (ri >> 1) & 7, dir = ri & 1;
                        rg_chain(F.lds, BIG, b, n, dir, (const bf16*)(F.ws + WS_WRG), F.A.in[I_LAM], F.A.in[I_RGBA], F.A.in[I_RGBI], F.A.in[I_CONVW], F.A.in[I_CONVB], dir ? HBb : HFb);
#endif
                    }
                }
            } else {
#ifndef MK_NO_ML
                bf16* HFb = (bf16*)Y; bf16* HBb = HFb + (size_t)M * D;
                for (int item = F.wg; item < 256 * MK_REP_SCAN; item += F.G) { const int ci = (item & 255) >> 1, vh = item & 1, b = ci >> 4, h = (ci >> 1) & 7, dir = ci & 1;
                    chain_scan<1>(F.lds, BIG, NP1, h * 128, 1024 + h * 128, 2048 + h * 256 + vh * 128, GATES, dir * 16 + h, b, dir,
                                  dir ? HBb : HFb, D, h * 256 + vh * 128, false, nullptr, nullptr, F.A.in[I_MLBG][dir * 16 + h], F.A.in[I_MLBG][dir * 16 + 8 + h]);
                }
#endif
            }
        }
        SEAM(pb + 4);
        if (INL(5)) { for (int rep_ = 0; rep_ < MK_REP_COMB; ++rep_) { if (layer == 0) comb0_rows(F, 0, M); else comb1_rows(F, MC, M); } }
        SEAM(pb + 5);
        if (INL(6)) {
            pg8::Gemm g{U, (const bf16*)(F.ws + W_MO), M, D, D}; pg8::MixedOrder S; S.init(MLAT, D, F.G, F.wg, D, MC / 256, !last ? MC : 0, 4);
            pg8::EpiY E{Yb, D, YC, (size_t)MC * D, D / 64};
            for (int rep_ = 0; rep_ < MK_REP_GEMM; ++rep_) pg8::gemm_phase<pg8::EpiY, pg8::MixedOrder, PG8_ALIGN, PG8_SP2>(F.lds, g, S, E);
        }
        SEAM(pb + 6);
        if (INL(7)) nrm_rows<false, true, true>(F, rlo2, M, 1.0f, ng + 3 * D, modl, 5, ng + 4 * D, modl, 6, 7);
        SEAM(pb + 7);
        if (INL(8)) { pg8::Gemm g{U + (size_t)rlo2 * D, (const bf16*)(F.ws + W_F2I), M - rlo2, 2 * DFF, D}; pg8::StaticOrder S; S.init(M - rlo2, 2 * DFF, F.G, F.wg, D); pg8::EpiSwiglu E{BIG + (size_t)rlo2 * DFF, DFF};
            for (int rep_ = 0; rep_ < MK_REP_GEMM; ++rep_) pg8::gemm_phase<pg8::EpiSwiglu, pg8::StaticOrder, PG8_ALIGN, PG8_SP2>(F.lds, g, S, E); }
        SEAM(pb + 8);
        if (INL(9)) {
            pg8::Gemm g{BIG, (const bf16*)(F.ws + W_F2O), M, D, DFF}; pg8::MixedOrder S; S.init(MLAT, D, F.G, F.wg, DFF, MC / 256, !last ? MC : 0, 4);
            pg8::EpiY E{Yb, D, YC, (size_t)MC * D, DFF / 64};
            for (int rep_ = 0; rep_ < MK_REP_GEMM; ++rep_) pg8::gemm_phase<pg8::EpiY, pg8::MixedOrder, PG8_ALIGN, PG8_SP2>(F.lds, g, S, E);
        }
        SEAM(pb + 9);
        if (INL(10)) {
            if (!last) { nrm_rows<false, true, true>(F, 0, M, 0.5f, ng + 5 * D, modl, 8, F.A.in[I_NORMG] + 6 * D, MOD + (size_t)9 * 18432, 0, 1); __syncthreads(); cvt_layer<1>(F); }
            else nrm_rows<false, true, false>(F, MC, M, 0.5f, ng + 5 * D, modl, 8, nullptr, nullptr, 0, 0);
        }
        SEAM(pb + 10);
    }
#undef IN
#undef SEAM
}

extern "C" void kernel_launch(void* const* d_in, const int* in_sizes, int n_in, void* d_out, int out_size, void* d_ws, size_t ws_size, hipStream_t stream) {
    static int grid = 0;
    if (grid == 0) {
        if (n_in != 27 || out_size != MLAT * D || ws_size < WS_END) { fprintf(stderr, "kernel_launch: unexpected problem (n_in %d, out %d, ws %zu; need ws >= %zu); nothing launched\n", n_in, out_size, ws_size, (size_t)WS_END); grid = -1; return; }
        int dev = 0, cus = 0, per_cu = 0;
        if (hipGetDevice(&dev) != hipSuccess || hipDeviceGetAttribute(&cus, hipDeviceAttributeMultiprocessorCount, dev) != hipSuccess) { fprintf(stderr, "kernel_launch: device query failed\n"); grid = -1; return; }
        if (hipFuncSetAttribute((const void*)mk_fwd, hipFuncAttributeMaxDynamicSharedMemorySize, LDS_BYTES) != hipSuccess) { fprintf(stderr, "kernel_launch: hipFuncSetAttribute failed\n"); grid = -1; return; }
        if (hipOccupancyMaxActiveBlocksPerMultiprocessor(&per_cu, (const void*)mk_fwd, NWAVES * 64, LDS_BYTES) != hipSuccess || per_cu < 1)
            fprintf(stderr, "kernel_launch: note: occupancy query reports %d workgroups per CU\n", per_cu);
        (void)hipGetLastError();
        grid = cus;
    }
    if (grid < 0) return;
    if (hipMemsetAsync((char*)d_ws + WS_CTL, 0, CTL_ZERO_BYTES, stream) != hipSuccess) { fprintf(stderr, "kernel_launch: memset failed\n"); return; }
    Args a{};
    for (int i = 0; i < 27; ++i) a.in[i] = (const float*)d_in[i];
    a.out = (float*)d_out; a.ws = (unsigned char*)d_ws;
#if defined(MK_SPLIT)
    for (int p = 0; p < MK_LAST_PHASE; ++p) { a.ph_lo = p; a.ph_hi = p + 1; hipLaunchKernelGGL(mk_fwd, dim3(grid), dim3(NWAVES * 64), LDS_BYTES, stream, a); }
#else
    a.ph_lo = 0; a.ph_hi = MK_LAST_PHASE;
    hipLaunchKernelGGL(mk_fwd, dim3(grid), dim3(NWAVES * 64), LDS_BYTES, stream, a);
#endif
    const hipError_t le = hipPeekAtLastError();
    if (le != hipSuccess) fprintf(stderr, "kernel_launch: launch failed: %s\n", hipGetErrorName(le));
}
```

Baseline: 12.31 ms.

## Split persistent grid into two independent batch groups with per-group barriers

Partitions the persistent workgroups into two groups, each bound to four XCDs and processing half of the batch, with separate workspace buffers and a group-local cross-XCD barrier in place of the grid-wide one. Per-layer bf16 weights are stored separately so both layers' weights can be converted up front instead of converting layer 1 in the middle of the last phase. The aim is to cut global barrier cost and keep each group's traffic in its own XCD caches, in exchange for smaller GEMMs per group, duplicated weight reads and a larger workspace.

```diff
diff --git a/kernel.hip b/kernel.hip
--- a/kernel.hip
+++ b/kernel.hip
@@ -18,11 +18,11 @@
 struct Gemm { const bf16_t* A; const bf16_t* Bt; int M, N, K; };
 
 struct StaticOrder {
-    int nM, nN, nwg, G, c, nt, pm0;
-    __host__ __device__ void init(int M, int N, int G_, int c_, int K_ = 0, int pm0_ = 0) { nM = M / BM; nN = N / BM; nwg = nM * nN; G = G_; c = c_; nt = K_ / BK; pm0 = pm0_; }
+    int nM, nN, nwg, G, c, nt, pm0, nx;
+    __host__ __device__ void init(int M, int N, int G_, int c_, int K_ = 0, int pm0_ = 0, int nx_ = NXCD) { nM = M / BM; nN = N / BM; nwg = nM * nN; G = G_; c = c_; nt = K_ / BK; pm0 = pm0_; nx = nx_; }
     __host__ __device__ bool next(int i, Unit& u) const {
         const long L = (long)i * G + c; if (L >= nwg) return false;
-        int wgid = (int)L; { const int q = nwg / NXCD, r = nwg % NXCD, xcd = wgid % NXCD, off = wgid / NXCD; wgid = (xcd < r ? xcd * (q + 1) : r * (q + 1) + (xcd - r) * q) + off; }
+        int wgid = (int)L; { const int q = nwg / nx, r = nwg % nx, xcd = wgid % nx, off = wgid / nx; wgid = (xcd < r ? xcd * (q + 1) : r * (q + 1) + (xcd - r) * q) + off; }
         const int nig = WGM * nN, gid = wgid / nig, fm = gid * WGM, gsz = (nM - fm) < WGM ? (nM - fm) : WGM;
         u.pm = pm0 + fm + ((wgid % nig) % gsz); u.pn = (wgid % nig) / gsz; u.pk = 0; u.koff = 0; u.nt = nt; return true;
     }
@@ -31,7 +31,7 @@
 };
 struct MixedOrder : StaticOrder {
     int nMs, nS, nwgS, nts;
-    __host__ __device__ void init(int M, int N, int G_, int c_, int K_, int pm0_, int Ms, int nS_) { StaticOrder::init(M, N, G_, c_, K_, pm0_); nMs = Ms / BM; nS = nS_; nwgS = nMs * nN * nS; nts = K_ / BK / nS_; }
+    __host__ __device__ void init(int M, int N, int G_, int c_, int K_, int pm0_, int Ms, int nS_, int nx_ = NXCD) { StaticOrder::init(M, N, G_, c_, K_, pm0_, nx_); nMs = Ms / BM; nS = nS_; nwgS = nMs * nN * nS; nts = K_ / BK / nS_; }
     __host__ __device__ bool next(int i, Unit& u) const {
         const long L = (long)i * G + c; if (L < nwg) return StaticOrder::next(i, u);
         const int l = (int)(L - nwg); if (l >= nwgS) return false;
@@ -252,30 +252,34 @@
 
 constexpr int NWAVES = 8;
 constexpr int D = 2048, NB = 8, SEQ = 4096, CTXL = 256, DFF = 5632, NMOD = 9;
-constexpr int MC = NB * CTXL;
-constexpr int MLAT = NB * SEQ;
+constexpr int NGRP = 2, NBG = NB / NGRP;
+constexpr int MC = NBG * CTXL;
+constexpr int MLAT = NBG * SEQ;
 constexpr int M = MC + MLAT;
 constexpr int NP0 = 5376, NP1 = 6400;
 constexpr int NCH = (CTXL + SEQ) / 64;
+constexpr int KSPLIT = 4;
 constexpr float EPS = 1e-6f;
 constexpr float QSCALE = 0.08838834764831845f;
 
 constexpr size_t MiB = 1u << 20;
 constexpr size_t WS_CTL = 0, CTL_ZERO_BYTES = 1 * MiB;
 constexpr size_t WS_MOD = 1 * MiB;
-constexpr size_t WS_GATES = 3 * MiB;
+constexpr size_t WS_GATES = 3 * MiB, GATES_G = (size_t)M * 32 * 4;
 constexpr size_t WS_WRG = 8 * MiB;
 constexpr size_t WS_PE = 9 * MiB;
 constexpr size_t WS_HCTX = 10 * MiB;
-constexpr size_t WS_W = 26 * MiB;
-constexpr size_t W_F1I = WS_W, W_F1O = W_F1I + 44 * MiB, W_F2I = W_F1O + 22 * MiB, W_F2O = W_F2I + 44 * MiB, W_MI = W_F2O + 22 * MiB, W_MO = W_MI + 25 * MiB;
-constexpr size_t WS_U = 192 * MiB;
-constexpr size_t WS_Y = 328 * MiB;
-constexpr size_t WS_BIG = 600 * MiB;
-constexpr size_t WS_YC = 1025 * MiB;
-constexpr size_t WS_END = 1089 * MiB;
-static_assert(W_MO + 8 * MiB <= WS_U && WS_U + (size_t)M * D * 2 <= WS_Y && WS_Y + (size_t)M * D * 4 <= WS_BIG && WS_BIG + (size_t)M * NP1 * 2 <= WS_YC && WS_YC + (size_t)4 * MC * D * 4 <= WS_END, "ws map");
+constexpr size_t WS_W = 26 * MiB, W_LAYER = 165 * MiB;
+constexpr size_t W_F1I = 0, W_F1O = W_F1I + 44 * MiB, W_F2I = W_F1O + 22 * MiB, W_F2O = W_F2I + 44 * MiB, W_MI = W_F2O + 22 * MiB, W_MO = W_MI + 25 * MiB;
+constexpr size_t WS_U = 356 * MiB, U_G = (size_t)M * D * 2;
+constexpr size_t WS_Y = 492 * MiB, Y_G = (size_t)M * D * 4;
+constexpr size_t WS_BIG = 764 * MiB, BIG_G = (size_t)M * NP1 * 2;
+constexpr size_t YC_OFF = (size_t)M * D * 2;
+constexpr size_t WS_END = 1189 * MiB;
+static_assert(W_MO + 8 * MiB <= W_LAYER && WS_W + 2 * W_LAYER <= WS_U && WS_U + NGRP * U_G <= WS_Y && WS_Y + NGRP * Y_G <= WS_BIG && WS_BIG + NGRP * BIG_G <= WS_END, "ws map");
+static_assert(YC_OFF + (size_t)KSPLIT * MC * D * 4 <= Y_G && WS_GATES + NGRP * GATES_G <= WS_WRG, "ws map (group blocks)");
 constexpr int CW_BAR = 4096;
+constexpr int CW_W1READY = 64;
 
 constexpr int SCR_BYTES = 151552;
 constexpr int LDSCTL_OFF = SCR_BYTES;
@@ -321,17 +325,16 @@
     if ((++_sp & 255u) == 0u) { if (xb_ld(&(bar)[XB_TMO])) break; if (_sp > XB_SPIN_CAP) { atomicAdd(&(bar)[XB_TMO], 1u); break; } } } } while (0)
 
 struct XcdBarrier {
-    unsigned* bar; unsigned x;
+    unsigned* bar; unsigned x; unsigned ntot;
     volatile LAS unsigned* st;
 };
 
-__device__ __forceinline__ XcdBarrier xcd_barrier_post(unsigned* bar, volatile LAS unsigned* st) {
-    XcdBarrier b; b.bar = bar; b.x = xb_xcc_id(); b.st = st;
+__device__ __forceinline__ XcdBarrier xcd_barrier_post(unsigned* bar, volatile LAS unsigned* st, unsigned ntot) {
+    XcdBarrier b; b.bar = bar; b.x = xb_xcc_id(); b.st = st; b.ntot = ntot;
     if (threadIdx.x == 0) (void)xb_add(&bar[XB_XCNT(b.x)], 1u);
     return b;
 }
-__device__ __forceinline__ void xcd_barrier_complete(unsigned* bar, unsigned x, unsigned& nloc, unsigned& nx) {
-    const unsigned G = gridDim.x * gridDim.y * gridDim.z;
+__device__ __forceinline__ void xcd_barrier_complete(unsigned* bar, unsigned x, unsigned G, unsigned& nloc, unsigned& nx) {
     unsigned sum, cnt, mine, sp = 0u;
     for (;;) {
         sum = 0u; cnt = 0u; mine = 0u;
@@ -351,7 +354,7 @@
         unsigned* bar = b.bar;
         __builtin_amdgcn_s_waitcnt(0);
         unsigned nloc = b.st[0], nx = b.st[1];
-        if (nloc == 0u) { xcd_barrier_complete(bar, b.x, nloc, nx); b.st[0] = nloc; b.st[1] = nx; }
+        if (nloc == 0u) { xcd_barrier_complete(bar, b.x, b.ntot, nloc, nx); b.st[0] = nloc; b.st[1] = nx; }
         const unsigned old = xb_add(&bar[XB_XSUB(b.x)], 1u);
         const unsigned gen = old / nloc;
         if (old + 1u == (gen + 1u) * nloc) {
@@ -377,9 +380,15 @@
 struct Frame {
     LAS unsigned char* lds;
     int G, wg, NGW;
+    int grp;
     float* out; unsigned char* ws;
     const Args& A;
 };
+__device__ __forceinline__ bf16* gU(const Frame& F) { return (bf16*)(F.ws + WS_U + (size_t)F.grp * U_G); }
+__device__ __forceinline__ bf16* gY(const Frame& F) { return (bf16*)(F.ws + WS_Y + (size_t)F.grp * Y_G); }
+__device__ __forceinline__ bf16* gBIG(const Frame& F) { return (bf16*)(F.ws + WS_BIG + (size_t)F.grp * BIG_G); }
+__device__ __forceinline__ float* gYC(const Frame& F) { return (float*)(F.ws + WS_Y + (size_t)F.grp * Y_G + YC_OFF); }
+__device__ __forceinline__ float* gGATES(const Frame& F) { return (float*)(F.ws + WS_GATES + (size_t)F.grp * GATES_G); }
 enum { I_X = 0, I_C, I_CTX, I_CCTX, I_WMOD, I_BMOD, I_NORMG, I_F1WI, I_F1WO, I_F2WI, I_F2WO, I_ABWI, I_WALPHA2, I_BALPHA, I_GLANG, I_CONVW, I_CONVB, I_RGWA, I_RGBA, I_RGWI, I_RGBI, I_LAM, I_ABWO, I_MLWI, I_MLBG, I_MLNG, I_MLWO };
 
 __device__ __forceinline__ void pre_mod(Frame& F) {
@@ -462,28 +471,28 @@
     const float* f2i = F.A.in[I_F2WI] + (size_t)LAYER * D * 2 * DFF; const float* f2o = F.A.in[I_F2WO] + (size_t)LAYER * DFF * D;
     for (int it = gw_; it < NITEMS; it += F.NGW) {
         int r = it;
-        if (r < I0) { cvt_item<1>(f1i, D, 2 * DFF, (bf16*)(F.ws + W_F1I), scr, r, lane_); continue; } r -= I0;
-        if (r < I1) { cvt_item<0>(f1o, DFF, D, (bf16*)(F.ws + W_F1O), scr, r, lane_); continue; } r -= I1;
-        if (r < I0) { cvt_item<1>(f2i, D, 2 * DFF, (bf16*)(F.ws + W_F2I), scr, r, lane_); continue; } r -= I0;
-        if (r < I1) { cvt_item<0>(f2o, DFF, D, (bf16*)(F.ws + W_F2O), scr, r, lane_); continue; } r -= I1;
-        if (r < I4) { if (LAYER == 0) cvt_item<2>(F.A.in[I_ABWI], D, 5152, (bf16*)(F.ws + W_MI), scr, r, lane_); else cvt_item<0>(F.A.in[I_MLWI], D, 6176, (bf16*)(F.ws + W_MI), scr, r, lane_); continue; } r -= I4;
-        if (r < I5) { cvt_item<0>(LAYER == 0 ? F.A.in[I_ABWO] : F.A.in[I_MLWO], D, D, (bf16*)(F.ws + W_MO), scr, r, lane_); continue; } r -= I5;
+        if (r < I0) { cvt_item<1>(f1i, D, 2 * DFF, (bf16*)(F.ws + WS_W + LAYER * W_LAYER + W_F1I), scr, r, lane_); continue; } r -= I0;
+        if (r < I1) { cvt_item<0>(f1o, DFF, D, (bf16*)(F.ws + WS_W + LAYER * W_LAYER + W_F1O), scr, r, lane_); continue; } r -= I1;
+        if (r < I0) { cvt_item<1>(f2i, D, 2 * DFF, (bf16*)(F.ws + WS_W + LAYER * W_LAYER + W_F2I), scr, r, lane_); continue; } r -= I0;
+        if (r < I1) { cvt_item<0>(f2o, DFF, D, (bf16*)(F.ws + WS_W + LAYER * W_LAYER + W_F2O), scr, r, lane_); continue; } r -= I1;
+        if (r < I4) { if (LAYER == 0) cvt_item<2>(F.A.in[I_ABWI], D, 5152, (bf16*)(F.ws + WS_W + LAYER * W_LAYER + W_MI), scr, r, lane_); else cvt_item<0>(F.A.in[I_MLWI], D, 6176, (bf16*)(F.ws + WS_W + LAYER * W_LAYER + W_MI), scr, r, lane_); continue; } r -= I4;
+        if (r < I5) { cvt_item<0>(LAYER == 0 ? F.A.in[I_ABWO] : F.A.in[I_MLWO], D, D, (bf16*)(F.ws + WS_W + LAYER * W_LAYER + W_MO), scr, r, lane_); continue; } r -= I5;
         if (LAYER == 0) { const int mi = r >> 3, sub = r & 7, dir = mi >> 4, mat = (mi >> 3) & 1, n = mi & 7;
             const float* src = (mat ? F.A.in[I_RGWI] : F.A.in[I_RGWA]) + (size_t)(dir * 8 + n) * 128 * 128;
             cvt_item<0>(src, 128, 128, (bf16*)(F.ws + WS_WRG) + (size_t)mi * 128 * 128, scr, sub, lane_); }
     }
     constexpr int PR0 = LAYER == 0 ? 5152 : 6176, PR1 = LAYER == 0 ? NP0 : NP1;
-    u32x4* z = (u32x4*)((bf16*)(F.ws + W_MI) + (size_t)PR0 * D);
+    u32x4* z = (u32x4*)((bf16*)(F.ws + WS_W + LAYER * W_LAYER + W_MI) + (size_t)PR0 * D);
     for (int i = F.wg * 512 + tid_; i < (PR1 - PR0) * D / 8; i += F.G * 512) z[i] = (u32x4){0u, 0u, 0u, 0u};
 }
 
-__device__ __forceinline__ float* hrow(Frame& F, int r) { return r < MC ? (float*)(F.ws + WS_HCTX) + (size_t)r * D : F.out + (size_t)(r - MC) * D; }
+__device__ __forceinline__ float* hrow(Frame& F, int r) { return r < MC ? (float*)(F.ws + WS_HCTX) + (size_t)(r + F.grp * MC) * D : F.out + (size_t)((r - MC) + F.grp * MLAT) * D; }
 template <bool INIT, bool HAS_Y, bool HAS_U>
 __device__ __forceinline__ void nrm_rows(Frame& F, int row_lo, int row_hi, float wgt, const float* gpost, const float* mod_g, int gate_slot,
                                          const float* gpre, const float* mod_u, int shift_slot, int scale_slot) {
     const int tid_ = fresh_tid(); const int lane_ = tid_ & 63, wave_ = __builtin_amdgcn_readfirstlane(tid_ >> 6);
     constexpr int R = 8;
-    const bf16* Yb = (const bf16*)(F.ws + WS_Y); bf16* U = (bf16*)(F.ws + WS_U); const float* PE = (const float*)(F.ws + WS_PE);
+    const bf16* Yb = gY(F); bf16* U = gU(F); const float* PE = (const float*)(F.ws + WS_PE);
     LAS float* PS = (LAS float*)F.lds;
     const int col = 256 * wave_ + 4 * lane_;
     const int nblk = (row_hi - row_lo) / R;
@@ -494,7 +503,7 @@
     __syncthreads();
     for (int blk = F.wg; blk < nblk; blk += F.G) {
         const int r0 = row_lo + blk * R;
-        const int bb = r0 < MC ? 8 : (r0 - MC) >> 12;
+        const int bb = r0 < MC ? 8 : F.grp * NBG + ((r0 - MC) >> 12);
         if (bb != cur_bb) { cur_bb = bb;
             if (HAS_Y) gt = *(const f32x4*)(mod_g + ((size_t)bb * 9 + gate_slot) * D + col);
             if (HAS_U) { sh = *(const f32x4*)(mod_u + ((size_t)bb * 9 + shift_slot) * D + col); sc = *(const f32x4*)(mod_u + ((size_t)bb * 9 + scale_slot) * D + col) + 1.0f; } }
@@ -502,9 +511,9 @@
 #pragma unroll
         for (int i = 0; i < R; ++i) { const int r = r0 + i;
             if (INIT) {
-                if (r < MC) hv[i] = *(const f32x4*)(F.A.in[I_CTX] + (size_t)r * D + col);
+                if (r < MC) hv[i] = *(const f32x4*)(F.A.in[I_CTX] + (size_t)(r + F.grp * MC) * D + col);
                 else { const int t = (r - MC) & (SEQ - 1), prow = t >> 6, pcol = t & 63;
-                    const f32x4 xv = *(const f32x4*)(F.A.in[I_X] + (size_t)(r - MC) * D + col);
+                    const f32x4 xv = *(const f32x4*)(F.A.in[I_X] + (size_t)((r - MC) + F.grp * MLAT) * D + col);
                     const f32x4 pv = col < 1024 ? *(const f32x4*)(PE + prow * 1024 + col) : *(const f32x4*)(PE + pcol * 1024 + col - 1024);
                     hv[i] = xv + pv; }
             } else hv[i] = *(const f32x4*)(hrow(F, r) + col);
@@ -513,8 +522,11 @@
             f32x4 yv[R];
 #pragma unroll
             for (int i = 0; i < R; ++i) {
-                if (r0 < MC) { const float* yc = (const float*)(F.ws + WS_YC) + (size_t)(r0 + i) * D + col;
-                    yv[i] = (*(const f32x4*)yc + *(const f32x4*)(yc + (size_t)MC * D)) + (*(const f32x4*)(yc + (size_t)2 * MC * D) + *(const f32x4*)(yc + (size_t)3 * MC * D)); }
+                if (r0 < MC) { const float* yc = gYC(F) + (size_t)(r0 + i) * D + col;
+                    f32x4 s = *(const f32x4*)yc;
+#pragma unroll
+                    for (int k = 1; k < KSPLIT; ++k) s = s + *(const f32x4*)(yc + (size_t)k * MC * D);
+                    yv[i] = s; }
                 else { const u32x2 w = *(const u32x2*)(Yb + (size_t)(r0 + i) * D + col); yv[i] = (f32x4){bflo(w.x), bfhi(w.x), bflo(w.y), bfhi(w.y)}; } }
 #pragma unroll
             for (int i = 0; i < R; ++i) { const float ss = wave_sum((yv[i].x * yv[i].x + yv[i].y * yv[i].y) + (yv[i].z * yv[i].z + yv[i].w * yv[i].w)); if (lane_ == 0) PS[i * 8 + wave_] = ss; }
@@ -550,8 +562,8 @@
 __device__ __forceinline__ u32x4 pack8(const float (&f)[8]) { u32x4 o; o.x = pk2(f[0], f[1]); o.y = pk2(f[2], f[3]); o.z = pk2(f[4], f[5]); o.w = pk2(f[6], f[7]); return o; }
 __device__ __forceinline__ void comb0_rows(Frame& F, int row_lo, int row_hi) {
     const int tid_ = fresh_tid(); const int lane_ = tid_ & 63, wave_ = __builtin_amdgcn_readfirstlane(tid_ >> 6), gw_ = F.wg * NWAVES + wave_; (void)lane_; (void)gw_;
-    const bf16* OFb = (const bf16*)(F.ws + WS_Y); const bf16* OBb = OFb + (size_t)M * 1024; const bf16* HFb = OBb + (size_t)M * 1024; const bf16* HBb = HFb + (size_t)M * 1024;
-    const bf16* P = (const bf16*)(F.ws + WS_BIG); bf16* U = (bf16*)(F.ws + WS_U); const float* gg = F.A.in[I_GLANG];
+    const bf16* OFb = gY(F); const bf16* OBb = OFb + (size_t)M * 1024; const bf16* HFb = OBb + (size_t)M * 1024; const bf16* HBb = HFb + (size_t)M * 1024;
+    const bf16* P = gBIG(F); bf16* U = gU(F); const float* gg = F.A.in[I_GLANG];
     const int e0 = 16 * lane_;
     for (int r = row_lo + gw_; r < row_hi; r += F.NGW) {
 #pragma unroll
@@ -593,8 +605,8 @@
 }
 __device__ __forceinline__ void comb1_rows(Frame& F, int row_lo, int row_hi) {
     const int tid_ = fresh_tid(); const int lane_ = tid_ & 63, wave_ = __builtin_amdgcn_readfirstlane(tid_ >> 6), gw_ = F.wg * NWAVES + wave_; (void)lane_; (void)gw_;
-    const bf16* HFb = (const bf16*)(F.ws + WS_Y); const bf16* HBb = HFb + (size_t)M * D;
-    const bf16* P = (const bf16*)(F.ws + WS_BIG); bf16* U = (bf16*)(F.ws + WS_U); const float* gg = F.A.in[I_MLNG];
+    const bf16* HFb = gY(F); const bf16* HBb = HFb + (size_t)M * D;
+    const bf16* P = gBIG(F); bf16* U = gU(F); const float* gg = F.A.in[I_MLNG];
     const int e0 = 32 * lane_;
     for (int r = row_lo + gw_; r < row_hi; r += F.NGW) {
         float a[32]; float ss = 0.f;
@@ -903,23 +915,23 @@
     __syncthreads();
 }
 
-#ifndef MK_REP_SCAN
-#define MK_REP_SCAN 1
-#endif
 #ifndef MK_LAST_PHASE
 #define MK_LAST_PHASE 24
 #endif
 constexpr int NPH = 24;
 __global__ void __launch_bounds__(NWAVES * 64, 2) mk_fwd(Args args) {
     extern __shared__ __attribute__((aligned(16))) unsigned char lds_raw[];
-    Frame F{(LAS unsigned char*)lds_raw, (int)gridDim.x, (int)blockIdx.x, (int)gridDim.x * NWAVES, args.out, args.ws, args};
+    const int GA = (int)gridDim.x, bx = (int)blockIdx.x;
+    const int grp = (bx >> 2) & 1, gi = ((bx >> 3) << 2) | (bx & 3), GG = GA >> 1;
+    Frame FA{(LAS unsigned char*)lds_raw, GA, bx, GA * NWAVES, 0, args.out, args.ws, args};
+    Frame F{(LAS unsigned char*)lds_raw, GG, gi, GG * NWAVES, grp, args.out, args.ws, args};
     volatile LAS unsigned* MISC = (volatile LAS unsigned*)(F.lds + LDSCTL_OFF);
     for (int u = threadIdx.x; u < (LDS_BYTES - LDSCTL_OFF) / 4; u += NWAVES * 64) ((LAS unsigned*)(F.lds + LDSCTL_OFF))[u] = 0u;
     __syncthreads();
     const int lo = args.ph_lo, hi = args.ph_hi;
-    const bool multi = (hi - lo) > 1;
-    XcdBarrier bar; bar.bar = (unsigned*)(F.ws + WS_CTL) + CW_BAR; bar.x = 0; bar.st = nullptr;
-    if (multi) bar = xcd_barrier_post((unsigned*)(F.ws + WS_CTL) + CW_BAR, MISC + 8);
+    unsigned* ctl = (unsigned*)(F.ws + WS_CTL);
+    XcdBarrier barA = xcd_barrier_post(ctl + CW_BAR, MISC + 8, (unsigned)GA);
+    XcdBarrier barG = xcd_barrier_post(ctl + CW_BAR + (1 + grp) * XCD_BAR_WORDS, MISC + 12, (unsigned)GG);
 #ifndef MK_REP_GEMM
 #define MK_REP_GEMM 1
 #endif
@@ -929,6 +941,9 @@
 #ifndef MK_REP_COMB
 #define MK_REP_COMB 1
 #endif
+#ifndef MK_REP_CVT
+#define MK_REP_CVT 1
+#endif
 #ifndef MK_OFFMASK
 #define MK_OFFMASK 0x7FF
 #endif
@@ -937,82 +952,87 @@
 #endif
 #define IN(k) (lo <= (k) && (k) < hi)
 #define INL(o) (((MK_OFFMASK >> (o)) & 1) && IN(pb + (o)))
-#define SEAM(k) do { if (IN(k) && IN((k) + 1)) xcd_barrier(bar); } while (0)
+#define SEAM(k) do { if (IN(k) && IN((k) + 1)) xcd_barrier(barG); } while (0)
     float* MOD = (float*)(F.ws + WS_MOD);
-    bf16* U = (bf16*)(F.ws + WS_U); bf16* Yb = (bf16*)(F.ws + WS_Y); float* Y = (float*)(F.ws + WS_Y); float* YC = (float*)(F.ws + WS_YC); bf16* BIG = (bf16*)(F.ws + WS_BIG); float* GATES = (float*)(F.ws + WS_GATES);
-
-    if ((MK_PREMASK & 1) && IN(0)) { pre_mod(F); pre_pe(F); cvt_layer<0>(F); }
-    SEAM(0);
-    if ((MK_PREMASK & 2) && IN(1)) nrm_rows<true, false, true>(F, 0, M, 0.f, nullptr, nullptr, 0, F.A.in[I_NORMG], MOD, 0, 1);
+    bf16* U = gU(F); bf16* Yb = gY(F); bf16* BIG = gBIG(F); float* GATES = gGATES(F); float* YC = gYC(F);
+
+    if ((MK_PREMASK & 1) && IN(0)) { pre_mod(FA); pre_pe(FA); for (int rep_ = 0; rep_ < MK_REP_CVT; ++rep_) cvt_layer<0>(FA); }
+    if (IN(0) && IN(1)) xcd_barrier(barA);
+    if ((MK_PREMASK & 2) && IN(1)) {
+        if (grp == 1) {
+            for (int rep_ = 0; rep_ < MK_REP_CVT; ++rep_) cvt_layer<1>(F);
+            xcd_barrier(barG);
+            if (gi == 0 && threadIdx.x == 0) __hip_atomic_store(ctl + CW_W1READY, 1u, __ATOMIC_RELAXED, __HIP_MEMORY_SCOPE_AGENT);
+        }
+        nrm_rows<true, false, true>(F, 0, M, 0.f, nullptr, nullptr, 0, F.A.in[I_NORMG], MOD, 0, 1);
+    }
     SEAM(1);
     for (int layer = 0; layer < 2; ++layer) {
         const int pb = 2 + 11 * layer; const bool last = layer == 1;
         const float* ng = F.A.in[I_NORMG] + (size_t)layer * 6 * D; const float* modl = MOD + (size_t)layer * 9 * 18432;
         const int NP = layer == 0 ? NP0 : NP1;
         const int rlo2 = last ? MC : 0;
-        if (INL(0)) { pg8::Gemm g{U, (const bf16*)(F.ws + W_F1I), M, 2 * DFF, D}; pg8::StaticOrder S; S.init(M, 2 * DFF, F.G, F.wg, D); pg8::EpiSwiglu E{BIG, DFF};
+        const unsigned char* W = F.ws + WS_W + (size_t)layer * W_LAYER;
+        if (layer == 1 && IN(pb)) {
+            if (threadIdx.x == 0) { unsigned sp = 0; while (__hip_atomic_load(ctl + CW_W1READY, __ATOMIC_RELAXED, __HIP_MEMORY_SCOPE_AGENT) == 0u) { __builtin_amdgcn_s_sleep(4); if (++sp > (1u << 22)) { atomicAdd(ctl + CW_BAR + XB_TMO, 1u); break; } }
+                __builtin_amdgcn_fence(__ATOMIC_ACQUIRE, "agent"); asm volatile("s_waitcnt vmcnt(0)" ::: "memory"); }
+            __syncthreads();
+        }
+        if (INL(0)) { pg8::Gemm g{U, (const bf16*)(W + W_F1I), M, 2 * DFF, D}; pg8::StaticOrder S; S.init(M, 2 * DFF, F.G, F.wg, D, 0, 4); pg8::EpiSwiglu E{BIG, DFF};
             for (int rep_ = 0; rep_ < MK_REP_GEMM; ++rep_) pg8::gemm_phase<pg8::EpiSwiglu, pg8::StaticOrder, PG8_ALIGN, PG8_SP2>(F.lds, g, S, E); }
         SEAM(pb + 0);
         if (INL(1)) {
-            pg8::Gemm g{BIG, (const bf16*)(F.ws + W_F1O), M, D, DFF}; pg8::MixedOrder S; S.init(MLAT, D, F.G, F.wg, DFF, MC / 256, true ? MC : 0, 4);
+            pg8::Gemm g{BIG, (const bf16*)(W + W_F1O), M, D, DFF}; pg8::MixedOrder S; S.init(MLAT, D, F.G, F.wg, DFF, MC / 256, MC, KSPLIT, 4);
             pg8::EpiY E{Yb, D, YC, (size_t)MC * D, DFF / 64};
             for (int rep_ = 0; rep_ < MK_REP_GEMM; ++rep_) pg8::gemm_phase<pg8::EpiY, pg8::MixedOrder, PG8_ALIGN, PG8_SP2>(F.lds, g, S, E);
         }
         SEAM(pb + 1);
         if (INL(2)) nrm_rows<false, true, true>(F, 0, M, 0.5f, ng + 1 * D, modl, 2, ng + 2 * D, modl, 3, 4);
         SEAM(pb + 2);
-        if (INL(3)) { pg8::Gemm g{U, (const bf16*)(F.ws + W_MI), M, NP, D}; pg8::StaticOrder S; S.init(M, NP, F.G, F.wg, D); pg8::EpiProj E{BIG, NP, GATES, NP / 256 - 1};
+        if (INL(3)) { pg8::Gemm g{U, (const bf16*)(W + W_MI), M, NP, D}; pg8::StaticOrder S; S.init(M, NP, F.G, F.wg, D, 0, 4); pg8::EpiProj E{BIG, NP, GATES, NP / 256 - 1};
             for (int rep_ = 0; rep_ < MK_REP_GEMM; ++rep_) pg8::gemm_phase<pg8::EpiProj, pg8::StaticOrder, PG8_ALIGN, PG8_SP2>(F.lds, g, S, E); }
         SEAM(pb + 3);
         if (INL(4)) {
             if (layer == 0) {
-                bf16* OFb = (bf16*)Y; bf16* OBb = OFb + (size_t)M * 1024; bf16* HFb = OBb + (size_t)M * 1024; bf16* HBb = HFb + (size_t)M * 1024;
-                for (int item = F.wg; item < 256 * MK_REP_SCAN; item += F.G) {
-                    if ((item & 255) < 128) {
-#ifndef MK_NO_GLA
-                        const int ci = (item & 255) >> 1, vh = item & 1, b = ci >> 3, h = (ci >> 1) & 3, dir = ci & 1;
+                bf16* OFb = Yb; bf16* OBb = OFb + (size_t)M * 1024; bf16* HFb = OBb + (size_t)M * 1024; bf16* HBb = HFb + (size_t)M * 1024;
+                for (int item = F.wg; item < 128 * MK_REP_SCAN; item += F.G) { const int it = item & 127;
+                    if (it < 64) { const int ci = it >> 1, vh = it & 1, b = ci >> 3, h = (ci >> 1) & 3, dir = ci & 1;
                         chain_scan<0>(F.lds, BIG, NP0, h * 128, 512 + h * 128, 1024 + h * 256 + vh * 128, GATES, dir * 16, b, dir,
                                       dir ? OBb : OFb, 1024, h * 256 + vh * 128, true, F.A.in[I_WALPHA2] + (size_t)dir * 16 * 512 + h * 128, F.A.in[I_BALPHA] + dir * 512 + h * 128, 0.f, 0.f);
-#endif
-                    } else {
-#ifndef MK_NO_RG
-                        const int ri = (item & 255) - 128, b = ri >> 4, n = (ri >> 1) & 7, dir = ri & 1;
+                    } else { const int ri = it - 64, b = ri >> 4, n = (ri >> 1) & 7, dir = ri & 1;
                         rg_chain(F.lds, BIG, b, n, dir, (const bf16*)(F.ws + WS_WRG), F.A.in[I_LAM], F.A.in[I_RGBA], F.A.in[I_RGBI], F.A.in[I_CONVW], F.A.in[I_CONVB], dir ? HBb : HFb);
-#endif
                     }
                 }
             } else {
-#ifndef MK_NO_ML
-                bf16* HFb = (bf16*)Y; bf16* HBb = HFb + (size_t)M * D;
-                for (int item = F.wg; item < 256 * MK_REP_SCAN; item += F.G) { const int ci = (item & 255) >> 1, vh = item & 1, b = ci >> 4, h = (ci >> 1) & 7, dir = ci & 1;
+                bf16* HFb = Yb; bf16* HBb = HFb + (size_t)M * D;
+                for (int item = F.wg; item < 128 * MK_REP_SCAN; item += F.G) { const int it = item & 127; const int ci = it >> 1, vh = it & 1, b = ci >> 4, h = (ci >> 1) & 7, dir = ci & 1;
                     chain_scan<1>(F.lds, BIG, NP1, h * 128, 1024 + h * 128, 2048 + h * 256 + vh * 128, GATES, dir * 16 + h, b, dir,
                                   dir ? HBb : HFb, D, h * 256 + vh * 128, false, nullptr, nullptr, F.A.in[I_MLBG][dir * 16 + h], F.A.in[I_MLBG][dir * 16 + 8 + h]);
                 }
-#endif
             }
         }
         SEAM(pb + 4);
         if (INL(5)) { for (int rep_ = 0; rep_ < MK_REP_COMB; ++rep_) { if (layer == 0) comb0_rows(F, 0, M); else comb1_rows(F, MC, M); } }
         SEAM(pb + 5);
         if (INL(6)) {
-            pg8::Gemm g{U, (const bf16*)(F.ws + W_MO), M, D, D}; pg8::MixedOrder S; S.init(MLAT, D, F.G, F.wg, D, MC / 256, !last ? MC : 0, 4);
+            pg8::Gemm g{U, (const bf16*)(W + W_MO), M, D, D}; pg8::MixedOrder S; S.init(MLAT, D, F.G, F.wg, D, MC / 256, last ? 0 : MC, KSPLIT, 4);
             pg8::EpiY E{Yb, D, YC, (size_t)MC * D, D / 64};
             for (int rep_ = 0; rep_ < MK_REP_GEMM; ++rep_) pg8::gemm_phase<pg8::EpiY, pg8::MixedOrder, PG8_ALIGN, PG8_SP2>(F.lds, g, S, E);
         }
         SEAM(pb + 6);
         if (INL(7)) nrm_rows<false, true, true>(F, rlo2, M, 1.0f, ng + 3 * D, modl, 5, ng + 4 * D, modl, 6, 7);
         SEAM(pb + 7);
-        if (INL(8)) { pg8::Gemm g{U + (size_t)rlo2 * D, (const bf16*)(F.ws + W_F2I), M - rlo2, 2 * DFF, D}; pg8::StaticOrder S; S.init(M - rlo2, 2 * DFF, F.G, F.wg, D); pg8::EpiSwiglu E{BIG + (size_t)rlo2 * DFF, DFF};
+        if (INL(8)) { pg8::Gemm g{U + (size_t)rlo2 * D, (const bf16*)(W + W_F2I), M - rlo2, 2 * DFF, D}; pg8::StaticOrder S; S.init(M - rlo2, 2 * DFF, F.G, F.wg, D, 0, 4); pg8::EpiSwiglu E{BIG + (size_t)rlo2 * DFF, DFF};
             for (int rep_ = 0; rep_ < MK_REP_GEMM; ++rep_) pg8::gemm_phase<pg8::EpiSwiglu, pg8::StaticOrder, PG8_ALIGN, PG8_SP2>(F.lds, g, S, E); }
         SEAM(pb + 8);
         if (INL(9)) {
-            pg8::Gemm g{BIG, (const bf16*)(F.ws + W_F2O), M, D, DFF}; pg8::MixedOrder S; S.init(MLAT, D, F.G, F.wg, DFF, MC / 256, !last ? MC : 0, 4);
+            pg8::Gemm g{BIG, (const bf16*)(W + W_F2O), M, D, DFF}; pg8::MixedOrder S; S.init(MLAT, D, F.G, F.wg, DFF, MC / 256, last ? 0 : MC, KSPLIT, 4);
             pg8::EpiY E{Yb, D, YC, (size_t)MC * D, DFF / 64};
             for (int rep_ = 0; rep_ < MK_REP_GEMM; ++rep_) pg8::gemm_phase<pg8::EpiY, pg8::MixedOrder, PG8_ALIGN, PG8_SP2>(F.lds, g, S, E);
         }
         SEAM(pb + 9);
         if (INL(10)) {
-            if (!last) { nrm_rows<false, true, true>(F, 0, M, 0.5f, ng + 5 * D, modl, 8, F.A.in[I_NORMG] + 6 * D, MOD + (size_t)9 * 18432, 0, 1); __syncthreads(); cvt_layer<1>(F); }
+            if (!last) nrm_rows<false, true, true>(F, 0, M, 0.5f, ng + 5 * D, modl, 8, F.A.in[I_NORMG] + 6 * D, MOD + (size_t)9 * 18432, 0, 1);
             else nrm_rows<false, true, false>(F, MC, M, 0.5f, ng + 5 * D, modl, 8, nullptr, nullptr, 0, 0);
         }
         SEAM(pb + 10);
@@ -1024,7 +1044,7 @@
 extern "C" void kernel_launch(void* const* d_in, const int* in_sizes, int n_in, void* d_out, int out_size, void* d_ws, size_t ws_size, hipStream_t stream) {
     static int grid = 0;
     if (grid == 0) {
-        if (n_in != 27 || out_size != MLAT * D || ws_size < WS_END) { fprintf(stderr, "kernel_launch: unexpected problem (n_in %d, out %d, ws %zu; need ws >= %zu); nothing launched\n", n_in, out_size, ws_size, (size_t)WS_END); grid = -1; return; }
+        if (n_in != 27 || out_size != NB * SEQ * D || ws_size < WS_END) { fprintf(stderr, "kernel_launch: unexpected problem (n_in %d, out %d, ws %zu; need ws >= %zu); nothing launched\n", n_in, out_size, ws_size, (size_t)WS_END); grid = -1; return; }
         int dev = 0, cus = 0, per_cu = 0;
         if (hipGetDevice(&dev) != hipSuccess || hipDeviceGetAttribute(&cus, hipDeviceAttributeMultiprocessorCount, dev) != hipSuccess) { fprintf(stderr, "kernel_launch: device query failed\n"); grid = -1; return; }
         if (hipFuncSetAttribute((const void*)mk_fwd, hipFuncAttributeMaxDynamicSharedMemorySize, LDS_BYTES) != hipSuccess) { fprintf(stderr, "kernel_launch: hipFuncSetAttribute failed\n"); grid = -1; return; }
@@ -1032,18 +1052,15 @@
             fprintf(stderr, "kernel_launch: note: occupancy query reports %d workgroups per CU\n", per_cu);
         (void)hipGetLastError();
         grid = cus;
+        if (grid % 8 != 0) { fprintf(stderr, "kernel_launch: %d CUs; this kernel splits the grid into two groups of whole XCD octets and needs a multiple of 16; nothing launched\n", cus); grid = -1; return; }
     }
     if (grid < 0) return;
     if (hipMemsetAsync((char*)d_ws + WS_CTL, 0, CTL_ZERO_BYTES, stream) != hipSuccess) { fprintf(stderr, "kernel_launch: memset failed\n"); return; }
     Args a{};
     for (int i = 0; i < 27; ++i) a.in[i] = (const float*)d_in[i];
     a.out = (float*)d_out; a.ws = (unsigned char*)d_ws;
-#if defined(MK_SPLIT)
-    for (int p = 0; p < MK_LAST_PHASE; ++p) { a.ph_lo = p; a.ph_hi = p + 1; hipLaunchKernelGGL(mk_fwd, dim3(grid), dim3(NWAVES * 64), LDS_BYTES, stream, a); }
-#else
     a.ph_lo = 0; a.ph_hi = MK_LAST_PHASE;
     hipLaunchKernelGGL(mk_fwd, dim3(grid), dim3(NWAVES * 64), LDS_BYTES, stream, a);
-#endif
     const hipError_t le = hipPeekAtLastError();
     if (le != hipSuccess) fprintf(stderr, "kernel_launch: launch failed: %s\n", hipGetErrorName(le));
 }
```

Result: no change. 12.18 ms (-1.1%).
